# Performance work log

Measured on AMD Instinct MI355X. Metric: run time of the kernel, lower is better.

Reference implementation:

```python
"""Hybrid interleaved backbone for a flow-matching / diffusion generator over latent tokens.

Four consecutive post-norm (DeepNorm) layers. Layer i uses token mixer (i mod 4):
  0: bidirectional multi-scale retention (RetNet, chunkwise-recurrent form)
  1: 2-D neighbourhood attention on the 64-wide latent grid (NATTEN style, relative-position bias)
  2: multi-head latent attention with low-rank KV and decoupled 2-D axial rotary key (DeepSeek-V3 style)
  3: bidirectional HGRN2 gated linear recurrence with state expansion (chunkwise form)
Each mixer is followed by a SwiGLU channel mixer. Every sub-layer is adaLN-modulated
(shift/scale/gate from SiLU(c) for latent tokens, SiLU(c_ctx) for context tokens).
The context is an un-noised prefix passing through the same weights; it reads only itself,
latent tokens read context + latent.

Inputs:  x (BATCH, SEQ, D_MODEL), c (BATCH, D_MODEL), ctx (BATCH, CTX_LEN, D_MODEL), c_ctx (D_MODEL,)
Output:  latent stream (BATCH, SEQ, D_MODEL)
"""
import jax, jax.numpy as jnp
from jax import lax
import numpy as np

D_MODEL = 1024
BATCH = 4
SEQ = 8192
DEPTH = 4

GRID_W = 64
CTX_LEN = 256
N_MIXERS = 4
D_FF = -(-8 * D_MODEL // (3 * 256)) * 256
DEEPNORM_ALPHA = (2 * DEPTH) ** 0.25
DEEPNORM_BETA = (8 * DEPTH) ** -0.25
LN_EPS = 1e-5
RMS_EPS = 1e-6
ROPE_BASE = 10000.0
CHUNK = 64
NEG_INF = -1e30

RET_HEADS = 4
RET_DK = D_MODEL // RET_HEADS
RET_DV = 2 * RET_DK
NA_HEADS = 16
NA_DH = D_MODEL // NA_HEADS
NA_WIN_ROWS = 8
NA_WIN_COLS = 16
NA_QBLOCK_W = 16
NA_BAND_W = NA_QBLOCK_W + NA_WIN_COLS
MLA_HEADS = 16
MLA_NOPE = 64
MLA_ROPE = 32
MLA_V = 64
MLA_Q_LORA = 512
MLA_KV_LORA = 256
MLA_QBLOCK = 128
HG_EXPAND = 128
HG_HEADS = D_MODEL // HG_EXPAND
HG_DI = D_MODEL // HG_HEADS
HG_FDIM = HG_HEADS * HG_EXPAND


def layer_norm(x, g, b):
    xf = x.astype(jnp.float32)
    xc = xf - jnp.mean(xf, -1, keepdims=True)
    var = jnp.mean(xc * xc, -1, keepdims=True)
    return (xc * lax.rsqrt(var + LN_EPS) * g.astype(jnp.float32) + b.astype(jnp.float32)).astype(x.dtype)


def rms_norm(x, g=None):
    xf = x.astype(jnp.float32)
    y = xf * lax.rsqrt(jnp.mean(xf * xf, -1, keepdims=True) + RMS_EPS)
    if g is not None:
        y = y * g.astype(jnp.float32)
    return y.astype(x.dtype)


def modulate(h, shift, scale):
    return h * (1 + scale) + shift


def axial_rope(n_tokens, rot_dim):
    t = jnp.arange(n_tokens)
    rows = (t // GRID_W).astype(jnp.float32)
    cols = (t % GRID_W).astype(jnp.float32)
    n_freq = rot_dim // 4
    inv = ROPE_BASE ** (-jnp.arange(n_freq, dtype=jnp.float32) / n_freq)
    ang = jnp.concatenate([rows[:, None] * inv, cols[:, None] * inv], -1)
    return jnp.cos(ang)[:, None, :], jnp.sin(ang)[:, None, :]


def apply_rope(x, cos, sin):
    x1, x2 = jnp.split(x.astype(jnp.float32), 2, axis=-1)
    return jnp.concatenate([x1 * cos - x2 * sin, x1 * sin + x2 * cos], -1).astype(x.dtype)


def chunk_gla(q, k, v, log_f, s0):
    '''Chunkwise form of S_t = diag(f_t) S_{t-1} + k_t v_t^T, o_t = S_t^T q_t.
    q, k, log_f: (B, H, L, dk); v: (B, H, L, dv); s0: (B, H, dk, dv). Returns o (B,H,L,dv), S_L.'''
    B, H, L, dk = q.shape
    dv = v.shape[-1]
    n = L // CHUNK

    def to_chunks(a):
        return a.astype(jnp.float32).reshape(B, H, n, CHUNK, a.shape[-1]).transpose(2, 0, 1, 3, 4)

    mask = jnp.tril(jnp.ones((CHUNK, CHUNK), bool))

    def step(S, inp):
        qi, ki, vi, gi = inp
        b = jnp.cumsum(gi, axis=-2)
        b_last = b[..., -1:, :]
        q_d = qi * jnp.exp(b)
        att = jnp.where(mask, jnp.einsum('bhtk,bhsk->bhts', q_d, ki * jnp.exp(-b)), 0.0)
        o = jnp.einsum('bhts,bhsv->bhtv', att, vi) + jnp.einsum('bhtk,bhkv->bhtv', q_d, S)
        S_new = jnp.exp(b_last[..., 0, :])[..., None] * S + jnp.einsum('bhsk,bhsv->bhkv', ki * jnp.exp(b_last - b), vi)
        return S_new, o

    S_fin, oc = lax.scan(step, s0, (to_chunks(q), to_chunks(k), to_chunks(v), to_chunks(log_f)))
    return oc.transpose(1, 2, 0, 3, 4).reshape(B, H, L, dv), S_fin


def bidirectional_scan(ctx_terms, lat_terms):
    '''Each terms tuple: (q, k_fwd, k_bwd, v, logf_fwd, logf_bwd) in (B, H, n, .) layout.
    Context: one scan per direction from a zero state. Latent: each direction starts from
    the final context state of that direction. Outputs of the two directions are summed.'''
    qc, kcf, kcb, vc, gcf, gcb = ctx_terms
    ql, klf, klb, vl, glf, glb = lat_terms
    B, H, _, dk = qc.shape
    s0 = jnp.zeros((B, H, dk, vc.shape[-1]), jnp.float32)
    flip = lambda t: jnp.flip(t, axis=2)
    o_cf, s_cf = chunk_gla(qc, kcf, vc, gcf, s0)
    o_cb, s_cb = chunk_gla(flip(qc), flip(kcb), flip(vc), flip(gcb), s0)
    o_lf, _ = chunk_gla(ql, klf, vl, glf, s_cf)
    o_lb, _ = chunk_gla(flip(ql), flip(klb), flip(vl), flip(glb), s_cb)
    return o_cf + flip(o_cb), o_lf + flip(o_lb)


def retention_mixer(a_ctx, a_lat, w_in, decay_param, w_out, want_ctx):
    B, L, _ = a_lat.shape
    hk, hv = RET_HEADS * RET_DK, RET_HEADS * RET_DV
    log_gamma = -jnp.exp(decay_param.astype(jnp.float32))

    def project(a, rope):
        n = a.shape[1]
        q, k, v, g = jnp.split(a @ w_in, [hk, 2 * hk, 2 * hk + hv], axis=-1)
        q = q.reshape(B, n, RET_HEADS, RET_DK)
        k = k.reshape(B, n, RET_HEADS, RET_DK)
        if rope is not None:
            q, k = apply_rope(q, *rope), apply_rope(k, *rope)
        k = k * RET_DK ** -0.5
        v = v.reshape(B, n, RET_HEADS, RET_DV)
        decay = lambda lg: jnp.broadcast_to(lg[None, :, None, None], (B, RET_HEADS, n, RET_DK))
        qh, kh, vh = (t.transpose(0, 2, 1, 3) for t in (q, k, v))
        return (qh, kh, kh, vh, decay(log_gamma[0]), decay(log_gamma[1])), g

    ctx_terms, g_ctx = project(a_ctx, None)
    lat_terms, g_lat = project(a_lat, axial_rope(L, RET_DK))
    o_ctx, o_lat = bidirectional_scan(ctx_terms, lat_terms)

    def readout(o, g):
        n = o.shape[2]
        y = rms_norm(o).transpose(0, 2, 1, 3).reshape(B, n, hv).astype(g.dtype)
        return (jax.nn.silu(g) * y) @ w_out

    return (readout(o_ctx, g_ctx) if want_ctx else None), readout(o_lat, g_lat)


def neighbourhood_mixer(a_ctx, a_lat, w_qkv, rpb, w_out, want_ctx):
    B, L, _ = a_lat.shape
    Lc = a_ctx.shape[1]
    rows = L // GRID_W
    wr = min(NA_WIN_ROWS, rows)
    scale = NA_DH ** -0.5
    q, k, v = jnp.split(a_lat @ w_qkv, 3, axis=-1)
    grid = lambda t: t.reshape(B, rows, GRID_W, NA_HEADS, NA_DH)
    q, k, v = grid(q * scale), grid(k), grid(v)
    qc, kc, vc = (t.reshape(B, Lc, NA_HEADS, NA_DH) for t in jnp.split(a_ctx @ w_qkv, 3, axis=-1))

    n_cb = GRID_W // NA_QBLOCK_W
    band0 = np.clip(np.arange(n_cb) * NA_QBLOCK_W - NA_WIN_COLS // 2, 0, GRID_W - NA_BAND_W)
    kcol = band0[:, None] + np.arange(NA_BAND_W)
    qcol = np.arange(GRID_W).reshape(n_cb, NA_QBLOCK_W)
    wstart = np.clip(qcol - NA_WIN_COLS // 2, 0, GRID_W - NA_WIN_COLS)
    kc3 = kcol[:, None, :]
    col_ok = (kc3 >= wstart[..., None]) & (kc3 < wstart[..., None] + NA_WIN_COLS)
    c_idx = np.clip(kc3 - qcol[..., None] + NA_WIN_COLS - 1, 0, 2 * NA_WIN_COLS - 2)

    def row(r):
        rs = jnp.clip(r - wr // 2, 0, rows - wr)
        qr = lax.dynamic_index_in_dim(q, r, axis=1, keepdims=False).reshape(B, n_cb, NA_QBLOCK_W, NA_HEADS, NA_DH)
        kb = lax.dynamic_slice_in_dim(k, rs, wr, axis=1)[:, :, kcol]
        vb = lax.dynamic_slice_in_dim(v, rs, wr, axis=1)[:, :, kcol]
        r_idx = rs + jnp.arange(wr) - r + NA_WIN_ROWS - 1
        bias = rpb[:, r_idx[None, None, :, None], c_idx[:, :, None, :]]
        s_lat = jnp.einsum('bnqhd,brnkhd->bhnqrk', qr, kb).astype(jnp.float32) + bias[None].astype(jnp.float32)
        s_lat = jnp.where(col_ok[:, :, None, :], s_lat, NEG_INF).reshape(B, NA_HEADS, n_cb, NA_QBLOCK_W, wr * NA_BAND_W)
        s_ctx = jnp.einsum('bnqhd,bchd->bhnqc', qr, kc).astype(jnp.float32)
        p = jax.nn.softmax(jnp.concatenate([s_lat, s_ctx], -1), -1).astype(v.dtype)
        p_lat = p[..., :wr * NA_BAND_W].reshape(B, NA_HEADS, n_cb, NA_QBLOCK_W, wr, NA_BAND_W)
        o = jnp.einsum('bhnqrk,brnkhd->bnqhd', p_lat, vb) + jnp.einsum('bhnqc,bchd->bnqhd', p[..., wr * NA_BAND_W:], vc)
        return o.reshape(B, GRID_W, NA_HEADS * NA_DH)

    o_lat = lax.map(row, jnp.arange(rows)).transpose(1, 0, 2, 3).reshape(B, L, NA_HEADS * NA_DH)
    y_ctx = None
    if want_ctx:
        s = jnp.einsum('bqhd,bkhd->bhqk', qc * scale, kc).astype(jnp.float32)
        p = jax.nn.softmax(s, -1).astype(vc.dtype)
        y_ctx = jnp.einsum('bhqk,bkhd->bqhd', p, vc).reshape(B, Lc, NA_HEADS * NA_DH) @ w_out
    return y_ctx, o_lat @ w_out


def mla_mixer(a_ctx, a_lat, w_down, q_norm, kv_norm, w_uq, w_ukv, w_out, want_ctx):
    B, L, _ = a_lat.shape
    scale = (MLA_NOPE + MLA_ROPE) ** -0.5

    def project(a, rope):
        n = a.shape[1]
        cq, ckv, kr = jnp.split(a @ w_down, [MLA_Q_LORA, MLA_Q_LORA + MLA_KV_LORA], axis=-1)
        q = (rms_norm(cq, q_norm) @ w_uq).reshape(B, n, MLA_HEADS, MLA_NOPE + MLA_ROPE)
        kv = (rms_norm(ckv, kv_norm) @ w_ukv).reshape(B, n, MLA_HEADS, MLA_NOPE + MLA_V)
        q_nope, q_rope = jnp.split(q, [MLA_NOPE], axis=-1)
        k_nope, v = jnp.split(kv, [MLA_NOPE], axis=-1)
        kr = kr[:, :, None, :]
        if rope is not None:
            q_rope, kr = apply_rope(q_rope, *rope), apply_rope(kr, *rope)
        q = jnp.concatenate([q_nope, q_rope], -1) * scale
        k = jnp.concatenate([k_nope, jnp.broadcast_to(kr, (B, n, MLA_HEADS, MLA_ROPE))], -1)
        return q, k, v

    qc, kc, vc = project(a_ctx, None)
    ql, kl, vl = project(a_lat, axial_rope(L, MLA_ROPE))
    k_all = jnp.concatenate([kc, kl], axis=1)
    v_all = jnp.concatenate([vc, vl], axis=1)

    def attend(qb, keys, vals):
        s = jnp.einsum('bqhd,bkhd->bhqk', qb, keys).astype(jnp.float32)
        p = jax.nn.softmax(s, -1).astype(vals.dtype)
        return jnp.einsum('bhqk,bkhd->bqhd', p, vals)

    nb = L // MLA_QBLOCK
    qblocks = ql.reshape(B, nb, MLA_QBLOCK, MLA_HEADS, MLA_NOPE + MLA_ROPE).transpose(1, 0, 2, 3, 4)
    o = lax.map(lambda qb: attend(qb, k_all, v_all), qblocks)
    o_lat = o.transpose(1, 0, 2, 3, 4).reshape(B, L, MLA_HEADS * MLA_V)
    y_ctx = attend(qc, kc, vc).reshape(B, -1, MLA_HEADS * MLA_V) @ w_out if want_ctx else None
    return y_ctx, o_lat @ w_out


def hgrn2_mixer(a_ctx, a_lat, w_in, lower_bounds, norm_g, w_out, layer_idx, want_ctx):
    B = a_lat.shape[0]
    lb_soft = jax.nn.softmax(lower_bounds.astype(jnp.float32), axis=0)
    lb = (jnp.cumsum(lb_soft, axis=0) - lb_soft[0])[layer_idx]

    def project(a):
        n = a.shape[1]
        q, f_f, f_b, i, g = jnp.split(a @ w_in, [HG_FDIM, 2 * HG_FDIM, 3 * HG_FDIM, 3 * HG_FDIM + HG_HEADS * HG_DI], axis=-1)
        heads = lambda t, d: t.reshape(B, n, HG_HEADS, d).transpose(0, 2, 1, 3)
        q = heads(jax.nn.silu(q), HG_EXPAND) * HG_EXPAND ** -0.5

        def gate(f):
            forget = lb + (1 - lb) * jax.nn.sigmoid(f.astype(jnp.float32))
            return heads(1 - forget, HG_EXPAND), heads(jnp.log(forget), HG_EXPAND)

        kf, gf = gate(f_f)
        kb, gb = gate(f_b)
        return (q, kf, kb, heads(i, HG_DI), gf, gb), g

    ctx_terms, g_ctx = project(a_ctx)
    lat_terms, g_lat = project(a_lat)
    o_ctx, o_lat = bidirectional_scan(ctx_terms, lat_terms)

    def readout(o, g):
        n = o.shape[2]
        y = rms_norm(o, norm_g).transpose(0, 2, 1, 3).reshape(B, n, HG_HEADS * HG_DI).astype(g.dtype)
        return (y * jax.nn.silu(g)) @ w_out

    return (readout(o_ctx, g_ctx) if want_ctx else None), readout(o_lat, g_lat)


def swiglu(a, w13, w2):
    gate, up = jnp.split(a @ w13, 2, axis=-1)
    return (jax.nn.silu(gate) * up) @ w2


def setup_inputs(seed: int = 0) -> dict:
    key = jax.random.key(seed)
    ks = iter(jax.random.split(key, 32))
    nrm = lambda shape, std: std * jax.random.normal(next(ks), shape, jnp.float32)
    D, F, beta = D_MODEL, D_FF, DEEPNORM_BETA
    ret_decay_base = jnp.log(-jnp.log1p(-(2.0 ** (-5.0 - jnp.arange(RET_HEADS, dtype=jnp.float32)))))
    return {
        'x': nrm((BATCH, SEQ, D), 1.0),
        'c': nrm((BATCH, D), 1.0),
        'ctx': nrm((BATCH, CTX_LEN, D), 1.0),
        'c_ctx': nrm((D,), 1.0),
        'ada_w': nrm((DEPTH, D, 6 * D), D ** -0.5),
        'ada_b': nrm((DEPTH, 6 * D), 0.01),
        'ln_g': 1.0 + nrm((DEPTH, 2, D), 0.01),
        'ln_b': nrm((DEPTH, 2, D), 0.01),
        'ffn_w13': nrm((DEPTH, D, 2 * F), D ** -0.5),
        'ffn_w2': nrm((DEPTH, F, D), beta * F ** -0.5),
        'ret_w_in': nrm((D, 2 * RET_HEADS * RET_DK + 2 * RET_HEADS * RET_DV), D ** -0.5),
        'ret_decay': ret_decay_base[None, :] + nrm((2, RET_HEADS), 0.01),
        'ret_w_out': nrm((RET_HEADS * RET_DV, D), beta * (RET_HEADS * RET_DV) ** -0.5),
        'na_w_qkv': nrm((D, 3 * NA_HEADS * NA_DH), D ** -0.5),
        'na_rpb': nrm((NA_HEADS, 2 * NA_WIN_ROWS - 1, 2 * NA_WIN_COLS - 1), 0.02),
        'na_w_out': nrm((NA_HEADS * NA_DH, D), beta * (NA_HEADS * NA_DH) ** -0.5),
        'mla_w_down': nrm((D, MLA_Q_LORA + MLA_KV_LORA + MLA_ROPE), D ** -0.5),
        'mla_q_norm': 1.0 + nrm((MLA_Q_LORA,), 0.01),
        'mla_kv_norm': 1.0 + nrm((MLA_KV_LORA,), 0.01),
        'mla_w_uq': nrm((MLA_Q_LORA, MLA_HEADS * (MLA_NOPE + MLA_ROPE)), MLA_Q_LORA ** -0.5),
        'mla_w_ukv': nrm((MLA_KV_LORA, MLA_HEADS * (MLA_NOPE + MLA_V)), MLA_KV_LORA ** -0.5),
        'mla_w_out': nrm((MLA_HEADS * MLA_V, D), beta * (MLA_HEADS * MLA_V) ** -0.5),
        'hg_w_in': nrm((D, 3 * HG_FDIM + 2 * HG_HEADS * HG_DI), D ** -0.5),
        'hg_lower_bounds': nrm((DEPTH, HG_FDIM), 0.1),
        'hg_norm_g': 1.0 + nrm((HG_DI,), 0.01),
        'hg_w_out': nrm((HG_HEADS * HG_DI, D), beta * (HG_HEADS * HG_DI) ** -0.5),
    }


def reference(x, c, ctx, c_ctx, ada_w, ada_b, ln_g, ln_b, ffn_w13, ffn_w2,
              ret_w_in, ret_decay, ret_w_out,
              na_w_qkv, na_rpb, na_w_out,
              mla_w_down, mla_q_norm, mla_kv_norm, mla_w_uq, mla_w_ukv, mla_w_out,
              hg_w_in, hg_lower_bounds, hg_norm_g, hg_w_out):
    h_lat, h_ctx = x, ctx
    cond_lat = jax.nn.silu(c)[:, None, :]
    cond_ctx = jax.nn.silu(c_ctx)[None, None, :]
    for i in range(DEPTH):
        want_ctx = i < DEPTH - 1
        m_lat = jnp.split(cond_lat @ ada_w[i] + ada_b[i], 6, axis=-1)
        m_ctx = jnp.split(cond_ctx @ ada_w[i] + ada_b[i], 6, axis=-1)
        a_lat = modulate(h_lat, m_lat[0], m_lat[1])
        a_ctx = modulate(h_ctx, m_ctx[0], m_ctx[1])
        kind = i % N_MIXERS
        if kind == 0:
            y_ctx, y_lat = retention_mixer(a_ctx, a_lat, ret_w_in, ret_decay, ret_w_out, want_ctx)
        elif kind == 1:
            y_ctx, y_lat = neighbourhood_mixer(a_ctx, a_lat, na_w_qkv, na_rpb, na_w_out, want_ctx)
        elif kind == 2:
            y_ctx, y_lat = mla_mixer(a_ctx, a_lat, mla_w_down, mla_q_norm, mla_kv_norm, mla_w_uq, mla_w_ukv, mla_w_out, want_ctx)
        else:
            y_ctx, y_lat = hgrn2_mixer(a_ctx, a_lat, hg_w_in, hg_lower_bounds, hg_norm_g, hg_w_out, i, want_ctx)
        h_lat = layer_norm(DEEPNORM_ALPHA * h_lat + m_lat[2] * y_lat, ln_g[i, 0], ln_b[i, 0])
        f_lat = swiglu(modulate(h_lat, m_lat[3], m_lat[4]), ffn_w13[i], ffn_w2[i])
        h_lat = layer_norm(DEEPNORM_ALPHA * h_lat + m_lat[5] * f_lat, ln_g[i, 1], ln_b[i, 1])
        if want_ctx:
            h_ctx = layer_norm(DEEPNORM_ALPHA * h_ctx + m_ctx[2] * y_ctx, ln_g[i, 0], ln_b[i, 0])
            f_ctx = swiglu(modulate(h_ctx, m_ctx[3], m_ctx[4]), ffn_w13[i], ffn_w2[i])
            h_ctx = layer_norm(DEEPNORM_ALPHA * h_ctx + m_ctx[5] * f_ctx, ln_g[i, 1], ln_b[i, 1])
    return h_lat
```

## Files before the change

### kernel.hip

```cpp
#include <hip/hip_runtime.h>
#include <hip/hip_cooperative_groups.h>
#include <cstdio>
#include <cstdint>
namespace cg = cooperative_groups;

#define DI __device__ __forceinline__
DI int tid_() { int t = threadIdx.x; asm volatile("" : "+v"(t)); return t; }
typedef unsigned short bf16_t;
typedef short bf16x8 __attribute__((ext_vector_type(8)));
typedef short s16x4 __attribute__((ext_vector_type(4)));
typedef float f32x4 __attribute__((ext_vector_type(4)));
typedef float f32x16 __attribute__((ext_vector_type(16)));
typedef unsigned u32x4 __attribute__((ext_vector_type(4)));
typedef unsigned u32x2 __attribute__((ext_vector_type(2)));

constexpr int NTHR = 512;
constexpr int T_ALL = 33792, PB = 8448, LC = 256, LL = 8192, DM = 1024, FF = 2816;
constexpr float ALPHA = 1.681792830507429f;
constexpr float LOG2E = 1.4426950408889634f;
constexpr size_t MiB = 1048576;

struct Params {
  const float *x, *c, *ctx, *cctx, *ada_w, *ada_b, *ln_g, *ln_b, *w13, *w2;
  const float *ret_w_in, *ret_decay, *ret_w_out, *na_w_qkv, *na_rpb, *na_w_out;
  const float *mla_w_down, *mla_q_norm, *mla_kv_norm, *mla_w_uq, *mla_w_ukv, *mla_w_out;
  const float *hg_w_in, *hg_lb, *hg_norm_g, *hg_w_out;
  float* out; char* ws;
};

constexpr size_t OFF_MODS = 0;
constexpr size_t OFF_TABR = 512 * 1024;
constexpr size_t OFF_TABM = OFF_TABR + 65536;
constexpr size_t OFF_LBV = OFF_TABM + 8192;
constexpr size_t OFF_RS = OFF_LBV + 4096;
constexpr size_t OFF_BAR = 896 * 1024;
constexpr size_t OFF_HCTX = 1 * MiB;
constexpr size_t OFF_A = 5 * MiB;
constexpr size_t OFF_W0 = 71 * MiB;
constexpr size_t OFF_BIG = 104 * MiB;
constexpr size_t OFF_WR = OFF_BIG;
constexpr size_t OFF_S = 180 * MiB;
constexpr size_t WS_NEED = 512 * MiB;
constexpr size_t W0_RETIN = OFF_W0, W0_RETOUT = W0_RETIN + (size_t)6144 * 1024 * 2, W0_W13 = W0_RETOUT + (size_t)1024 * 2048 * 2, W0_W2 = W0_W13 + (size_t)5632 * 1024 * 2;
constexpr size_t SZ_W13 = (size_t)5632 * 1024 * 2, SZ_W2 = (size_t)1024 * 2816 * 2, SZ_SQ = (size_t)1024 * 1024 * 2;
constexpr size_t W1_QKV = OFF_WR, W1_OUT = W1_QKV + (size_t)3072 * 1024 * 2, W1_W13 = W1_OUT + SZ_SQ, W1_W2 = W1_W13 + SZ_W13;
constexpr size_t W2_DOWN = W1_W2 + SZ_W2, W2_UQ = W2_DOWN + (size_t)1024 * 1024 * 2, W2_UKV = W2_UQ + (size_t)1536 * 512 * 2, W2_OUT = W2_UKV + (size_t)2048 * 256 * 2, W2_W13 = W2_OUT + SZ_SQ, W2_W2 = W2_W13 + SZ_W13;
constexpr size_t W3_IN = W2_W2 + SZ_W2, W3_OUT = W3_IN + (size_t)5120 * 1024 * 2, W3_W13 = W3_OUT + SZ_SQ, W3_W2 = W3_W13 + SZ_W13, W3_END = W3_W2 + SZ_W2;
static_assert(W3_END <= OFF_S, "rest weights overflow");
static_assert(W0_W2 + SZ_W2 <= OFF_BIG, "W0 overflow");
constexpr size_t SZ_T2048 = (size_t)T_ALL * 2048 * 2, SZ_T1024 = (size_t)T_ALL * 1024 * 2;
constexpr size_t R_QK = OFF_BIG, R_V = R_QK + SZ_T2048, R_O = R_V + SZ_T2048;
static_assert(R_O + SZ_T2048 <= WS_NEED, "retention overflow");
constexpr size_t N_Q = OFF_S, N_K = N_Q + SZ_T1024, N_VT = N_K + SZ_T1024;
constexpr size_t M_D0 = OFF_S, M_Q = M_D0 + (size_t)T_ALL * 1024 * 2, M_K = M_Q + (size_t)T_ALL * 1536 * 2, M_VT = M_K + (size_t)T_ALL * 1536 * 2;
static_assert(M_VT + SZ_T1024 <= WS_NEED, "mla overflow");
constexpr size_t H_P = OFF_S;
static_assert(H_P + (size_t)T_ALL * 5120 * 2 <= WS_NEED, "hgrn overflow");
constexpr size_t F_U = OFF_S;

typedef float f32x2 __attribute__((ext_vector_type(2)));
typedef __bf16 bf16x2_t __attribute__((ext_vector_type(2)));
DI unsigned pk2(float lo, float hi) { const f32x2 v = {lo, hi}; const bf16x2_t r = __builtin_convertvector(v, bf16x2_t); return __builtin_bit_cast(unsigned, r); }
DI float bflo(unsigned u) { return __uint_as_float(u << 16); }
DI float bfhi(unsigned u) { return __uint_as_float(u & 0xffff0000u); }
DI float bf2f(bf16_t v) { return __uint_as_float(((unsigned)v) << 16); }
DI bf16_t f2bf(float x) { return (bf16_t)(pk2(x, 0.f) & 0xffffu); }
DI float siluf(float x) { return x / (1.f + __expf(-x)); }
DI f32x4 mfma16(bf16x8 a, bf16x8 b, f32x4 c) { return __builtin_amdgcn_mfma_f32_16x16x32_bf16(a, b, c, 0, 0, 0); }
DI f32x16 mfma32(bf16x8 a, bf16x8 b, f32x16 c) { return __builtin_amdgcn_mfma_f32_32x32x16_bf16(a, b, c, 0, 0, 0); }
DI bf16x8 cat44(s16x4 lo, s16x4 hi) { return __builtin_shufflevector(lo, hi, 0, 1, 2, 3, 4, 5, 6, 7); }
DI bf16x8 pack8(float a0, float a1, float a2, float a3, float a4, float a5, float a6, float a7) {
  u32x4 p; p.x = pk2(a0, a1); p.y = pk2(a2, a3); p.z = pk2(a4, a5); p.w = pk2(a6, a7); return __builtin_bit_cast(bf16x8, p);
}
DI int clampi(int v, int lo, int hi) { return v < lo ? lo : (v > hi ? hi : v); }
DI float* hrow(float* hlat, float* hctx, int t) { const int b = t / PB, p = t - b * PB; return p < LC ? hctx + (size_t)(b * LC + p) * DM : hlat + (size_t)(b * LL + p - LC) * DM; }
DI const float* hrowc(const float* hlat, const float* hctx, int t) { const int b = t / PB, p = t - b * PB; return p < LC ? hctx + (size_t)(b * LC + p) * DM : hlat + (size_t)(b * LL + p - LC) * DM; }
DI int modvec(int t) { const int b = t / PB, p = t - b * PB; return p < LC ? 4 : b; }

template <int MODE> DI int srccol(int n) {
  if (MODE == 0) return n;
  if (MODE == 1) { const int c = n >> 5, s = (n >> 4) & 1, i = n & 15; return s * FF + 16 * c + i; }
  if (MODE == 2) { if (n >= 2048) return n; const int w = n & 255, j = w >> 1, s = w & 1; return (n & ~255) + s * 128 + j; }
  if (MODE == 3) { const int h = n / 96, w = n - h * 96; if (w < 64) return n; const int wp = w - 64, j = wp >> 1, s = wp & 1; return h * 96 + 64 + s * 16 + j; }
  if (MODE == 4) { if (n < 1024) return (n >> 6) * 128 + (n & 63); const int m = n - 1024; return (m >> 6) * 128 + 64 + (m & 63); }
  if (MODE == 5) return n < 800 ? n : -1;
  return n;
}
template <int MODE>
DI void convert_w(const float* __restrict__ src, int Nsrc, int K, bf16_t* __restrict__ dst, int Ndst, const float* __restrict__ kscale, float* ldsf) {
  const int tid = threadIdx.x, tn = Ndst / 64, tk = K / 64;
  for (int tile = blockIdx.x; tile < tn * tk; tile += gridDim.x) {
    const int n0 = (tile % tn) * 64, k0 = (tile / tn) * 64;
    __syncthreads();
    for (int e = tid; e < 4096; e += NTHR) {
      const int kk = e >> 6, nn = e & 63, sc = srccol<MODE>(n0 + nn);
      float v = sc >= 0 ? src[(size_t)(k0 + kk) * Nsrc + sc] : 0.f;
      if (kscale) v *= kscale[k0 + kk];
      ldsf[kk * 65 + nn] = v;
    }
    __syncthreads();
    { const int nn = tid >> 3, kc = tid & 7; const float* lp = ldsf + (kc * 8) * 65 + nn;
      u32x4 o; o.x = pk2(lp[0], lp[65]); o.y = pk2(lp[130], lp[195]); o.z = pk2(lp[260], lp[325]); o.w = pk2(lp[390], lp[455]);
      *(u32x4*)(dst + (size_t)(n0 + nn) * K + k0 + kc * 8) = o; }
  }
}

DI void ada_phase(const Params& p, float* ldsf) {
  const int tid = threadIdx.x, lane = tid & 63, w = tid >> 6;
  float* mods = (float*)(p.ws + OFF_MODS);
  __syncthreads();
  for (int e = tid; e < 5120; e += NTHR) { const int mv = e >> 10, k = e & 1023; const float cv = mv < 4 ? p.c[mv * 1024 + k] : p.cctx[k]; ldsf[e] = siluf(cv); }
  __syncthreads();
  float* red = ldsf + 5120;
  for (int item = blockIdx.x; item < 4 * 96; item += gridDim.x) {
    const int i = item / 96, n0 = (item % 96) * 64;
    const float* wp = p.ada_w + (size_t)i * 1024 * 6144 + n0 + lane;
    float a0 = 0.f, a1 = 0.f, a2 = 0.f, a3 = 0.f, a4 = 0.f;
#pragma unroll 8
    for (int kk = 0; kk < 128; ++kk) { const int k = w * 128 + kk; const float wv = wp[(size_t)k * 6144];
      a0 += ldsf[k] * wv; a1 += ldsf[1024 + k] * wv; a2 += ldsf[2048 + k] * wv; a3 += ldsf[3072 + k] * wv; a4 += ldsf[4096 + k] * wv; }
    red[(w * 5 + 0) * 64 + lane] = a0; red[(w * 5 + 1) * 64 + lane] = a1; red[(w * 5 + 2) * 64 + lane] = a2; red[(w * 5 + 3) * 64 + lane] = a3; red[(w * 5 + 4) * 64 + lane] = a4;
    __syncthreads();
    if (tid < 320) { const int mv = tid >> 6; float s = 0.f;
#pragma unroll
      for (int ww = 0; ww < 8; ++ww) s += red[(ww * 5 + mv) * 64 + lane];
      mods[(size_t)(i * 5 + mv) * 6144 + n0 + lane] = s + p.ada_b[i * 6144 + n0 + lane]; }
    __syncthreads();
  }
}
DI void tables_phase(const Params& p) {
  const int gt = blockIdx.x * NTHR + threadIdx.x, gn = gridDim.x * NTHR;
  float2* tabR = (float2*)(p.ws + OFF_TABR); float2* tabM = (float2*)(p.ws + OFF_TABM); float* lbv = (float*)(p.ws + OFF_LBV);
  for (int e = gt; e < 128 * 64; e += gn) { const int v = e >> 6, i = e & 63; const float inv = powf(10000.f, -(float)i / 64.f); const float ang = (float)v * inv; tabR[e] = make_float2(cosf(ang), sinf(ang)); }
  for (int e = gt; e < 128 * 8; e += gn) { const int v = e >> 3, i = e & 7; const float inv = powf(10000.f, -(float)i / 8.f); const float ang = (float)v * inv; tabM[e] = make_float2(cosf(ang), sinf(ang)); }
  for (int e = gt; e < 1024; e += gn) { const float l0 = p.hg_lb[e], l1 = p.hg_lb[1024 + e], l2 = p.hg_lb[2048 + e], l3 = p.hg_lb[3072 + e];
    const float mx = fmaxf(fmaxf(l0, l1), fmaxf(l2, l3)); const float e0 = expf(l0 - mx), e1 = expf(l1 - mx), e2 = expf(l2 - mx), e3 = expf(l3 - mx);
    lbv[e] = (e1 + e2 + e3) / (e0 + e1 + e2 + e3); }
}

DI void modulate_phase(const Params& p, const float* slat, const float* sctx, int layer) {
  const float* mods = (const float*)(p.ws + OFF_MODS); bf16_t* a = (bf16_t*)(p.ws + OFF_A);
  const int gt = blockIdx.x * NTHR + threadIdx.x, gn = gridDim.x * NTHR;
  for (int e = gt; e < T_ALL * 128; e += gn) {
    const int t = e >> 7, c0 = (e & 127) * 8; const float* s = hrowc(slat, sctx, t) + c0; const float* m = mods + (size_t)(layer * 5 + modvec(t)) * 6144;
    const f32x4 x0 = *(const f32x4*)s, x1 = *(const f32x4*)(s + 4), sh0 = *(const f32x4*)(m + c0), sh1 = *(const f32x4*)(m + c0 + 4), sc0 = *(const f32x4*)(m + 1024 + c0), sc1 = *(const f32x4*)(m + 1024 + c0 + 4);
    const f32x4 y0 = x0 * (1.f + sc0) + sh0, y1 = x1 * (1.f + sc1) + sh1;
    u32x4 o; o.x = pk2(y0[0], y0[1]); o.y = pk2(y0[2], y0[3]); o.z = pk2(y1[0], y1[1]); o.w = pk2(y1[2], y1[3]);
    *(u32x4*)(a + (size_t)t * 1024 + c0) = o;
  }
}
DI void ln_phase(const Params& p, int lnlayer, int lnidx, int ml, int js, bool write_a) {
  const float* mods = (const float*)(p.ws + OFF_MODS); bf16_t* a = (bf16_t*)(p.ws + OFF_A); float* hctx = (float*)(p.ws + OFF_HCTX);
  const int tid = threadIdx.x, lane = tid & 63, gw = blockIdx.x * 8 + (tid >> 6), nw = gridDim.x * 8;
  const float* gp = p.ln_g + (size_t)(lnlayer * 2 + lnidx) * 1024; const float* bp = p.ln_b + (size_t)(lnlayer * 2 + lnidx) * 1024;
  for (int t = gw; t < T_ALL; t += nw) {
    float* hr = hrow(p.out, hctx, t);
    f32x4 v[4]; float s = 0.f;
#pragma unroll
    for (int i = 0; i < 4; ++i) { v[i] = *(const f32x4*)(hr + i * 256 + lane * 4); s += (v[i][0] + v[i][1]) + (v[i][2] + v[i][3]); }
#pragma unroll
    for (int o = 1; o < 64; o <<= 1) s += __shfl_xor(s, o);
    const float mean = s * (1.f / 1024.f); float q = 0.f;
#pragma unroll
    for (int i = 0; i < 4; ++i) { v[i] = v[i] - mean; q += (v[i][0] * v[i][0] + v[i][1] * v[i][1]) + (v[i][2] * v[i][2] + v[i][3] * v[i][3]); }
#pragma unroll
    for (int o = 1; o < 64; o <<= 1) q += __shfl_xor(q, o);
    const float rstd = rsqrtf(q * (1.f / 1024.f) + 1e-5f);
    const float* m = mods + (size_t)(ml * 5 + modvec(t)) * 6144 + (size_t)js * 1024;
#pragma unroll
    for (int i = 0; i < 4; ++i) { const int c0 = i * 256 + lane * 4;
      const f32x4 y = v[i] * rstd * *(const f32x4*)(gp + c0) + *(const f32x4*)(bp + c0);
      *(f32x4*)(hr + c0) = y;
      if (write_a) { const f32x4 z = y * (1.f + *(const f32x4*)(m + 1024 + c0)) + *(const f32x4*)(m + c0); u32x2 o; o.x = pk2(z[0], z[1]); o.y = pk2(z[2], z[3]); *(u32x2*)(a + (size_t)t * 1024 + c0) = o; } }
  }
}

namespace pg8 {
#define PG8_LAS __attribute__((address_space(3)))
typedef unsigned short bf16_t;
typedef short bf16x8 __attribute__((ext_vector_type(8)));
typedef float f32x4 __attribute__((ext_vector_type(4)));
typedef unsigned u32x4 __attribute__((ext_vector_type(4)));
constexpr int BM = 256, BK = 64, HALF = 128, HTB = HALF * BK * 2  , STAGE_BYTES = 8 * HTB, NXCD = 8, WGM = 8;

__host__ __device__ __forceinline__ int lds_byte(int r, int c) { const int st = (r >> 4) * 2 + (c >> 5), rr = r & 15, cc = c & 31, ob = rr * 64 + cc * 2; return st * 1024 + (ob ^ (((ob >> 9) & 1) << 5)); }
__host__ __device__ __forceinline__ void stage_rc(int b, int& R, int& C) { const int st = b / 1024, sb = b % 1024, swz = sb ^ (((sb >> 9) & 1) << 5); R = (st >> 1) * 16 + swz / 64; C = (st & 1) * 32 + (swz % 64) / 2; }
__host__ __device__ __forceinline__ int perm32(int rho) { const int n = rho >> 4, i = rho & 15; return 8 * (i >> 2) + 4 * n + (i & 3); }

struct Unit { int pm, pn; };
struct Gemm { const bf16_t* A; const bf16_t* Bt; int M, N, K; };

struct StaticOrder {
    int nM, nN, nwg, G, c;
    __host__ __device__ void init(int M, int N, int G_, int c_) { nM = M / BM; nN = N / BM; nwg = nM * nN; G = G_; c = c_; }
    __host__ __device__ bool next(int i, Unit& u) const {
        const long L = (long)i * G + c; if (L >= nwg) return false;
        int wgid = (int)L; { const int q = nwg / NXCD, r = nwg % NXCD, xcd = wgid % NXCD, off = wgid / NXCD; wgid = (xcd < r ? xcd * (q + 1) : r * (q + 1) + (xcd - r) * q) + off; }
        const int nig = WGM * nN, gid = wgid / nig, fm = gid * WGM, gsz = (nM - fm) < WGM ? (nM - fm) : WGM;
        u.pm = fm + ((wgid % nig) % gsz); u.pn = (wgid % nig) / gsz; return true;
    }
    __device__ __forceinline__ void a_ready(const Unit&) const {}
    __device__ __forceinline__ void done(const Unit&) const {}
};
template <class Epi, class Sched, bool ALIGN_EPI = false, bool SP2 = false>
__device__ __forceinline__ void gemm_phase(PG8_LAS unsigned char* lds, const Gemm g, const Sched& S, const Epi& E) {
    const int tid = tid_(), wid = __builtin_amdgcn_readfirstlane(tid >> 6), lane = tid & 63, wr = wid >> 2, wc = wid & 3, fr = lane & 15, fq = lane >> 4;
    const int K = g.K, nt = K / BK;
    unsigned voffA[2], voffB[2];
#pragma unroll
    for (int i = 0; i < 2; ++i) { int R, C; stage_rc(tid * 16 + i * 8192, R, C); const int Rb = Epi::PERM ? ((R & ~31) + perm32(R & 31)) : R;
        voffA[i] = (unsigned)(R * K + C) * 2u; voffB[i] = (unsigned)(Rb * K + C) * 2u; }
    const size_t kstep = (size_t)(BK * 2);
    const size_t hstep = (size_t)HALF * K * 2;
    const size_t tstep = 2 * hstep;
    const unsigned ldsw = (unsigned)wid * 1024u;
    const int aoff = lds_byte(wr * 64 + fr, fq * 8), boff = lds_byte(wc * 32 + fr, fq * 8);
#define PG8_SA(b, h) (((b) * 2 + (h)) * HTB)
#define PG8_SB(b, h) ((4 + (b) * 2 + (h)) * HTB)
#define PG8_STAGE(bufoff, gbase, voff) do { _Pragma("unroll") for (int _i = 0; _i < 2; ++_i) \
        __builtin_amdgcn_global_load_lds((const unsigned*)((const char*)(gbase) + (voff)[_i]), (PG8_LAS unsigned*)(lds + (bufoff) + ldsw + _i * 8192), 16, 0, 0); } while (0)
#define PG8_LDA(dst, b, h) do { _Pragma("unroll") for (int m = 0; m < 4; ++m) _Pragma("unroll") for (int k = 0; k < 2; ++k) dst[m][k] = *(const PG8_LAS bf16x8*)(lds + PG8_SA(b, h) + aoff + m * 2048 + k * 1024); } while (0)
#define PG8_LDB(dst, b, h) do { _Pragma("unroll") for (int n = 0; n < 2; ++n) _Pragma("unroll") for (int k = 0; k < 2; ++k) dst[n][k] = *(const PG8_LAS bf16x8*)(lds + PG8_SB(b, h) + boff + n * 2048 + k * 1024); } while (0)
#define PG8_MMA(ai, bj, At, Bt) do { __builtin_amdgcn_s_setprio(1); _Pragma("unroll") for (int m = 0; m < 4; ++m) _Pragma("unroll") for (int n = 0; n < 2; ++n) _Pragma("unroll") for (int k = 0; k < 2; ++k) \
        acc[ai][bj][m][n] = __builtin_amdgcn_mfma_f32_16x16x32_bf16(Bt[n][k], At[m][k], acc[ai][bj][m][n], 0, 0, 0); __builtin_amdgcn_s_setprio(0); } while (0)
#define PG8_WAIT_V(n) asm volatile("s_waitcnt vmcnt(" #n ")" ::: "memory")
#define PG8_WAIT_L(n) asm volatile("s_waitcnt lgkmcnt(" #n ")" ::: "memory")
#define PG8_BAR __builtin_amdgcn_s_barrier()
#define PG8_SCHED __builtin_amdgcn_sched_barrier(0)
    Unit cur, nxt; int ui = 0;
    if (!S.next(0, cur)) return;
    f32x4 acc[2][2][4][2];
#pragma unroll
    for (int a = 0; a < 2; ++a)
#pragma unroll
        for (int b = 0; b < 2; ++b)
#pragma unroll
            for (int m = 0; m < 4; ++m)
#pragma unroll
                for (int n = 0; n < 2; ++n) acc[a][b][m][n] = (f32x4){0.f, 0.f, 0.f, 0.f};
    bf16x8 At[4][2], B0[2][2], B1[2][2];
    const char* cA = (const char*)g.A + (size_t)cur.pm * tstep; const char* cB = (const char*)g.Bt + (size_t)cur.pn * tstep;
    S.a_ready(cur);
    if constexpr (SP2) {
        PG8_STAGE(PG8_SB(0, 0), cB, voffB); PG8_STAGE(PG8_SB(0, 1), cB + hstep, voffB); PG8_STAGE(PG8_SA(0, 0), cA, voffA); PG8_STAGE(PG8_SA(0, 1), cA + hstep, voffA);
        if (wr == 1) PG8_BAR;
        PG8_WAIT_V(2); PG8_BAR;
        PG8_STAGE(PG8_SB(1, 0), cB + kstep, voffB); PG8_STAGE(PG8_SA(1, 0), cA + kstep, voffA); PG8_STAGE(PG8_SB(1, 1), cB + hstep + kstep, voffB);
        PG8_WAIT_V(6); PG8_BAR;
    } else {
        PG8_STAGE(PG8_SB(0, 0), cB, voffB); PG8_STAGE(PG8_SA(0, 0), cA, voffA); PG8_STAGE(PG8_SB(0, 1), cB + hstep, voffB); PG8_STAGE(PG8_SA(0, 1), cA + hstep, voffA);
        if (wr == 1) PG8_BAR;
        PG8_WAIT_V(4); PG8_BAR;
        PG8_STAGE(PG8_SB(1, 0), cB + kstep, voffB); PG8_STAGE(PG8_SA(1, 0), cA + kstep, voffA); PG8_STAGE(PG8_SB(1, 1), cB + hstep + kstep, voffB);
        PG8_WAIT_V(6); PG8_BAR;
    }
    for (;;) {
        const bool has_next = S.next(ui + 1, nxt);
        const char* nA = has_next ? (const char*)g.A + (size_t)nxt.pm * tstep : cA; const char* nB = has_next ? (const char*)g.Bt + (size_t)nxt.pn * tstep : cB;
        for (int t = 0; t < nt; t += 2) {
            const bool last = (t == nt - 2);
            const char* a1 = cA + (size_t)(t + 1) * kstep;
            const char* a2 = last ? nA : cA + (size_t)(t + 2) * kstep; const char* b2 = last ? nB : cB + (size_t)(t + 2) * kstep;
            const char* a3 = a2 + kstep; const char* b3 = b2 + kstep;
            if (last && has_next) S.a_ready(nxt);
            if constexpr (SP2) {
            PG8_LDB(B0, 0, 0); PG8_LDB(B1, 0, 1); PG8_SCHED; PG8_LDA(At, 0, 0); PG8_STAGE(PG8_SA(1, 1), a1 + hstep, voffA);
            PG8_WAIT_V(8); PG8_WAIT_L(0); PG8_BAR; PG8_MMA(0, 0, At, B0); PG8_MMA(0, 1, At, B1); PG8_BAR; PG8_SCHED;
            PG8_LDA(At, 0, 1); PG8_STAGE(PG8_SB(0, 0), b2, voffB); PG8_STAGE(PG8_SB(0, 1), b2 + hstep, voffB); PG8_STAGE(PG8_SA(0, 0), a2, voffA);
            PG8_WAIT_V(8); PG8_WAIT_L(0); PG8_BAR; PG8_MMA(1, 0, At, B0); PG8_MMA(1, 1, At, B1); PG8_BAR; PG8_SCHED;
            PG8_LDB(B0, 1, 0); PG8_LDB(B1, 1, 1); PG8_SCHED; PG8_LDA(At, 1, 0); PG8_STAGE(PG8_SA(0, 1), a2 + hstep, voffA);
            PG8_WAIT_V(8); PG8_WAIT_L(0); PG8_BAR; PG8_MMA(0, 0, At, B0); PG8_MMA(0, 1, At, B1); PG8_BAR; PG8_SCHED;
            PG8_LDA(At, 1, 1); PG8_STAGE(PG8_SB(1, 0), b3, voffB); PG8_STAGE(PG8_SB(1, 1), b3 + hstep, voffB); PG8_STAGE(PG8_SA(1, 0), a3, voffA);
            PG8_WAIT_V(8); PG8_WAIT_L(0); PG8_BAR; PG8_MMA(1, 0, At, B0); PG8_MMA(1, 1, At, B1); PG8_BAR; PG8_SCHED;
            } else {
            PG8_LDB(B0, 0, 0); PG8_SCHED; PG8_LDA(At, 0, 0); PG8_STAGE(PG8_SA(1, 1), a1 + hstep, voffA);
            PG8_WAIT_L(8); PG8_BAR; PG8_WAIT_L(0); PG8_MMA(0, 0, At, B0); PG8_BAR; PG8_SCHED;
            PG8_LDB(B1, 0, 1); PG8_STAGE(PG8_SB(0, 0), b2, voffB);
            PG8_BAR; PG8_WAIT_L(0); PG8_MMA(0, 1, At, B1); PG8_BAR;
            PG8_LDA(At, 0, 1); PG8_STAGE(PG8_SA(0, 0), a2, voffA);
            PG8_BAR; PG8_WAIT_L(0); PG8_MMA(1, 0, At, B0); PG8_BAR; PG8_SCHED;
            PG8_STAGE(PG8_SB(0, 1), b2 + hstep, voffB);
            PG8_WAIT_V(6); PG8_BAR; PG8_MMA(1, 1, At, B1); PG8_BAR;
            PG8_LDB(B0, 1, 0); PG8_SCHED; PG8_LDA(At, 1, 0); PG8_STAGE(PG8_SA(0, 1), a2 + hstep, voffA);
            PG8_WAIT_L(8); PG8_BAR; PG8_WAIT_L(0); PG8_MMA(0, 0, At, B0); PG8_BAR; PG8_SCHED;
            PG8_LDB(B1, 1, 1); PG8_STAGE(PG8_SB(1, 0), b3, voffB);
            PG8_BAR; PG8_WAIT_L(0); PG8_MMA(0, 1, At, B1); PG8_BAR;
            PG8_LDA(At, 1, 1); PG8_STAGE(PG8_SA(1, 0), a3, voffA);
            PG8_BAR; PG8_WAIT_L(0); PG8_MMA(1, 0, At, B0); PG8_BAR; PG8_SCHED;
            PG8_STAGE(PG8_SB(1, 1), b3 + hstep, voffB);
            PG8_WAIT_V(6); PG8_BAR; PG8_MMA(1, 1, At, B1); PG8_BAR;
            }
        }
        if constexpr (ALIGN_EPI) { if (wr == 0) PG8_BAR; }
        if constexpr (!Epi::AFTER_DRAIN) { E(acc, cur, wr, wc, fr, fq); S.done(cur); }
        if (!has_next) break;
#pragma unroll
        for (int a = 0; a < 2; ++a)
#pragma unroll
            for (int b = 0; b < 2; ++b)
#pragma unroll
                for (int m = 0; m < 4; ++m)
#pragma unroll
                    for (int n = 0; n < 2; ++n) acc[a][b][m][n] = (f32x4){0.f, 0.f, 0.f, 0.f};
        cur = nxt; cA = nA; cB = nB; ++ui;
        if constexpr (ALIGN_EPI) { if (wr == 1) PG8_BAR; }
    }
    PG8_WAIT_V(0);
    if constexpr (!ALIGN_EPI) { if (wr == 0) PG8_BAR; }
    PG8_BAR;
    if constexpr (Epi::AFTER_DRAIN) { E.fused(acc, cur, wr, wc, fr, fq, lds, wid, lane); S.done(cur); }
#undef PG8_SA
#undef PG8_SB
#undef PG8_STAGE
#undef PG8_LDA
#undef PG8_LDB
#undef PG8_MMA
#undef PG8_WAIT_V
#undef PG8_WAIT_L
#undef PG8_BAR
#undef PG8_SCHED
}
}

template <class E4> struct EpiWrap { static constexpr bool PERM = false, AFTER_DRAIN = false; E4 e;
  DI void operator()(const f32x4 (&acc)[2][2][4][2], const pg8::Unit& u, int wr, int wc, int fr, int fq) const {
#pragma unroll
    for (int ai = 0; ai < 2; ++ai)
#pragma unroll
      for (int m = 0; m < 4; ++m) { const int row = u.pm * 256 + ai * 128 + wr * 64 + m * 16 + fr;
#pragma unroll
        for (int bj = 0; bj < 2; ++bj) { const int col = u.pn * 256 + bj * 128 + wc * 32 + 4 * fq;
          if constexpr (E4::PAIR) e.pair(row, ((col - 4 * fq) >> 1) + 4 * fq, acc[ai][bj][m][0], acc[ai][bj][m][1]);
          else { e(row, col, acc[ai][bj][m][0]); e(row, col + 16, acc[ai][bj][m][1]); } }
        asm volatile("" ::: "memory"); }
  } };
template <class E4>
DI void big_gemm(const bf16_t* A, const bf16_t* W, int M, int N, int K, const E4& e4, char* lds) {
  __syncthreads();
  pg8::Gemm g{A, W, M, N, K}; pg8::StaticOrder S; S.init(M, N, (int)gridDim.x, (int)blockIdx.x); EpiWrap<E4> E{e4};
  pg8::gemm_phase<EpiWrap<E4>, pg8::StaticOrder, true, true>((PG8_LAS unsigned char*)lds, g, S, E);
  __syncthreads();
}
struct GemmArgs { const bf16_t* A; int lda; const bf16_t* W; int ldw; int M, N, K; };
constexpr int LDT = 72;
template <bool TRANS, class Epi>
DI void gemm_phase(const GemmArgs g, const Epi epi, char* lds) {
  const int tid = threadIdx.x, lane = tid & 63, w = tid >> 6, wm = w & 3, wn = w >> 2, g4 = lane >> 4, l16 = lane & 15;
  const int nN = g.N / 128, ntiles = (g.M / 256) * nN, nk = g.K / 64;
  bf16_t* As = (bf16_t*)lds; bf16_t* Bs = As + 256 * LDT;
  for (int tile = blockIdx.x; tile < ntiles; tile += gridDim.x) {
    const int pm = tile / nN, pn = tile - pm * nN;
    const bf16_t* Ag = g.A + (size_t)(pm * 256) * g.lda; const bf16_t* Wg = g.W + (size_t)(pn * 128) * g.ldw;
    f32x4 acc[4][4];
#pragma unroll
    for (int i = 0; i < 4; ++i)
#pragma unroll
      for (int j = 0; j < 4; ++j) acc[i][j] = (f32x4){0.f, 0.f, 0.f, 0.f};
    u32x4 ra[4], rb[2];
#pragma unroll
    for (int i = 0; i < 4; ++i) { const int c = tid + NTHR * i; ra[i] = *(const u32x4*)(Ag + (size_t)(c >> 3) * g.lda + (c & 7) * 8); }
#pragma unroll
    for (int i = 0; i < 2; ++i) { const int c = tid + NTHR * i; rb[i] = *(const u32x4*)(Wg + (size_t)(c >> 3) * g.ldw + (c & 7) * 8); }
    for (int kt = 0; kt < nk; ++kt) {
      __syncthreads();
#pragma unroll
      for (int i = 0; i < 4; ++i) { const int c = tid + NTHR * i; *(u32x4*)(As + (c >> 3) * LDT + (c & 7) * 8) = ra[i]; }
#pragma unroll
      for (int i = 0; i < 2; ++i) { const int c = tid + NTHR * i; *(u32x4*)(Bs + (c >> 3) * LDT + (c & 7) * 8) = rb[i]; }
      __syncthreads();
      if (kt + 1 < nk) { const int k0 = (kt + 1) * 64;
#pragma unroll
        for (int i = 0; i < 4; ++i) { const int c = tid + NTHR * i; ra[i] = *(const u32x4*)(Ag + (size_t)(c >> 3) * g.lda + k0 + (c & 7) * 8); }
#pragma unroll
        for (int i = 0; i < 2; ++i) { const int c = tid + NTHR * i; rb[i] = *(const u32x4*)(Wg + (size_t)(c >> 3) * g.ldw + k0 + (c & 7) * 8); } }
#pragma unroll
      for (int ks = 0; ks < 2; ++ks) {
        bf16x8 af[4], wf[4];
#pragma unroll
        for (int i = 0; i < 4; ++i) af[i] = *(const bf16x8*)(As + (wm * 64 + i * 16 + l16) * LDT + ks * 32 + g4 * 8);
#pragma unroll
        for (int j = 0; j < 4; ++j) wf[j] = *(const bf16x8*)(Bs + (wn * 64 + j * 16 + l16) * LDT + ks * 32 + g4 * 8);
#pragma unroll
        for (int i = 0; i < 4; ++i)
#pragma unroll
          for (int j = 0; j < 4; ++j) acc[i][j] = TRANS ? mfma16(af[i], wf[j], acc[i][j]) : mfma16(wf[j], af[i], acc[i][j]);
      }
    }
    const int mb = pm * 256 + wm * 64, nb = pn * 128 + wn * 64;
    if constexpr (Epi::PAIR) {
#pragma unroll
      for (int i = 0; i < 4; ++i)
#pragma unroll
        for (int j = 0; j < 2; ++j) epi.pair(mb + i * 16 + l16, (nb >> 1) + 16 * j + 4 * g4, acc[i][2 * j], acc[i][2 * j + 1]);
    } else {
#pragma unroll
      for (int i = 0; i < 4; ++i)
#pragma unroll
        for (int j = 0; j < 4; ++j) { if (TRANS) epi(mb + i * 16 + 4 * g4, nb + j * 16 + l16, acc[i][j]); else epi(mb + i * 16 + l16, nb + j * 16 + 4 * g4, acc[i][j]); }
    }
  }
}
DI void st4bf(bf16_t* p, f32x4 v) { u32x2 o; o.x = pk2(v[0], v[1]); o.y = pk2(v[2], v[3]); *(u32x2*)p = o; }
struct EpiStore { static constexpr bool PAIR = false; bf16_t* d0; bf16_t* d1; int split, ld0, ld1; float s0;
  DI void operator()(int m, int n, f32x4 v) const { if (n < split) st4bf(d0 + (size_t)m * ld0 + n, v * s0); else st4bf(d1 + (size_t)m * ld1 + (n - split), v); } };
struct EpiVT { static constexpr bool PAIR = false; bf16_t* vt; const float* rs;
  DI void operator()(int m, int n, f32x4 v) const { const int b = m / PB, pos = m - b * PB;
    if (rs) { v[0] *= rs[2 * m + 1]; v[1] *= rs[2 * m + 3]; v[2] *= rs[2 * m + 5]; v[3] *= rs[2 * m + 7]; }
    st4bf(vt + ((size_t)(b * 1024 + n)) * PB + pos, v); } };
struct EpiResid { static constexpr bool PAIR = false; const float* slat; const float* sctx; float* dlat; float* dctx; const float* gate;
  DI void operator()(int m, int n, f32x4 v) const { const int mv = modvec(m); const f32x4 hv = *(const f32x4*)(hrowc(slat, sctx, m) + n); const f32x4 gt = *(const f32x4*)(gate + (size_t)mv * 6144 + n);
    *(f32x4*)(hrow(dlat, dctx, m) + n) = ALPHA * hv + gt * v; } };
struct EpiSwiglu { static constexpr bool PAIR = true; bf16_t* u;
  DI void pair(int m, int f, f32x4 gt, f32x4 up) const { f32x4 r; r[0] = siluf(gt[0]) * up[0]; r[1] = siluf(gt[1]) * up[1]; r[2] = siluf(gt[2]) * up[2]; r[3] = siluf(gt[3]) * up[3]; st4bf(u + (size_t)m * FF + f, r); } };
struct EpiRetQK { static constexpr bool PAIR = false; bf16_t* qk; const float2* tabR;
  DI void operator()(int m, int n, f32x4 v) const { const int b = m / PB, pp = m - b * PB;
    if (pp >= LC) { const int pos = pp - LC, row = pos >> 6, col = pos & 63; const int j0 = (n & 255) >> 1;
      const int vv = j0 < 64 ? row : col; const float2 c0 = tabR[vv * 64 + (j0 & 63)], c1 = tabR[vv * 64 + ((j0 + 1) & 63)];
      const float a0 = v[0] * c0.x - v[1] * c0.y, b0 = v[0] * c0.y + v[1] * c0.x, a1 = v[2] * c1.x - v[3] * c1.y, b1 = v[2] * c1.y + v[3] * c1.x; v = (f32x4){a0, b0, a1, b1}; }
    if (n >= 1024) v = v * 0.0625f;
    st4bf(qk + (size_t)m * 2048 + n, v); } };
struct EpiHg { static constexpr bool PAIR = false; bf16_t* ph;
  DI void operator()(int m, int n, f32x4 v) const { if (n < 1024) { v[0] = siluf(v[0]); v[1] = siluf(v[1]); v[2] = siluf(v[2]); v[3] = siluf(v[3]); v = v * 0.08838834764831845f; } st4bf(ph + (size_t)m * 5120 + n, v); } };
struct EpiMlaQ { static constexpr bool PAIR = false; bf16_t* q; const float* rs; const float2* tabM;
  DI void operator()(int m, int n, f32x4 v) const { v = v * (rs[2 * m] * 0.10206207261596577f * LOG2E); const int h = n / 96, w = n - h * 96; const int b = m / PB, pp = m - b * PB;
    if (w >= 64 && pp >= LC) { const int pos = pp - LC, row = pos >> 6, col = pos & 63; const int j0 = (w - 64) >> 1; const int vv = j0 < 8 ? row : col; const float2 c0 = tabM[vv * 8 + (j0 & 7)], c1 = tabM[vv * 8 + ((j0 + 1) & 7)];
      const float a0 = v[0] * c0.x - v[1] * c0.y, b0 = v[0] * c0.y + v[1] * c0.x, a1 = v[2] * c1.x - v[3] * c1.y, b1 = v[2] * c1.y + v[3] * c1.x; v = (f32x4){a0, b0, a1, b1}; }
    st4bf(q + (size_t)m * 1536 + n, v); } };
struct EpiMlaK { static constexpr bool PAIR = false; bf16_t* k; const float* rs;
  DI void operator()(int m, int n, f32x4 v) const { v = v * rs[2 * m + 1]; st4bf(k + (size_t)m * 1536 + (n >> 6) * 96 + (n & 63), v); } };

DI void mla_stats_phase(const Params& p) {
  const bf16_t* d0 = (const bf16_t*)(p.ws + M_D0); bf16_t* km = (bf16_t*)(p.ws + M_K); float* rs = (float*)(p.ws + OFF_RS); const float2* tabM = (const float2*)(p.ws + OFF_TABM);
  const int tid = threadIdx.x, lane = tid & 63, gw = blockIdx.x * 8 + (tid >> 6), nw = gridDim.x * 8;
  for (int t = gw; t < T_ALL; t += nw) {
    const bf16_t* r = d0 + (size_t)t * 1024;
    const u32x4 a = *(const u32x4*)(r + lane * 8); const u32x2 c = *(const u32x2*)(r + 512 + lane * 4);
    float sq = bflo(a.x) * bflo(a.x) + bfhi(a.x) * bfhi(a.x) + bflo(a.y) * bflo(a.y) + bfhi(a.y) * bfhi(a.y) + bflo(a.z) * bflo(a.z) + bfhi(a.z) * bfhi(a.z) + bflo(a.w) * bflo(a.w) + bfhi(a.w) * bfhi(a.w);
    float sk = bflo(c.x) * bflo(c.x) + bfhi(c.x) * bfhi(c.x) + bflo(c.y) * bflo(c.y) + bfhi(c.y) * bfhi(c.y);
#pragma unroll
    for (int o = 1; o < 64; o <<= 1) { sq += __shfl_xor(sq, o); sk += __shfl_xor(sk, o); }
    if (lane == 0) { rs[2 * t] = rsqrtf(sq * (1.f / 512.f) + 1e-6f); rs[2 * t + 1] = rsqrtf(sk * (1.f / 256.f) + 1e-6f); }
    if (lane < 16) { const int j = lane; float x1 = bf2f(r[768 + j]), x2 = bf2f(r[768 + 16 + j]); const int b = t / PB, pp = t - b * PB;
      if (pp >= LC) { const int pos = pp - LC, row = pos >> 6, col = pos & 63; const float2 cs = tabM[(j < 8 ? row : col) * 8 + (j & 7)]; const float o1 = x1 * cs.x - x2 * cs.y, o2 = x1 * cs.y + x2 * cs.x; x1 = o1; x2 = o2; }
      const unsigned pr = pk2(x1, x2);
#pragma unroll
      for (int h = 0; h < 16; ++h) *(unsigned*)(km + (size_t)t * 1536 + h * 96 + 64 + 2 * j) = pr; }
  }
}

constexpr int KLD = 104, VLD = 72;
DI void mla_attn_phase(const Params& p, char* lds) {
  const bf16_t* Qm = (const bf16_t*)(p.ws + M_Q); const bf16_t* Km = (const bf16_t*)(p.ws + M_K); const bf16_t* vT = (const bf16_t*)(p.ws + M_VT); bf16_t* o = (bf16_t*)(p.ws + OFF_A);
  const int tid = threadIdx.x, lane = tid & 63, w = tid >> 6, c = lane & 31, hh = lane >> 5;
  constexpr int KB = 64 * KLD, VB = 64 * VLD;
  bf16_t* Ks = (bf16_t*)lds; bf16_t* Vs = Ks + 3 * KB;
  for (int item = blockIdx.x; item < 2048 + 64; item += gridDim.x) {
    int b, h, qbase, nkt;
    if (item < 2048) { b = item >> 9; h = (item >> 5) & 15; qbase = LC + (item & 31) * 256; nkt = 132; } else { const int it = item - 2048; b = it >> 4; h = it & 15; qbase = 0; nkt = 4; }
    const size_t tokbase = (size_t)b * PB;
    const bf16_t* qp = Qm + (tokbase + qbase + w * 32 + c) * 1536 + h * 96 + hh * 8;
    bf16x8 qf[6];
#pragma unroll
    for (int ks = 0; ks < 6; ++ks) qf[ks] = *(const bf16x8*)(qp + ks * 16);
    const bf16_t* kg = Km + tokbase * 1536 + h * 96; const bf16_t* vg = vT + (size_t)(b * 16 + h) * 64 * PB;
    const int kr0 = tid / 12, kc0 = tid - kr0 * 12, e1 = tid + NTHR, kr1 = e1 / 12, kc1 = e1 - kr1 * 12; const bool k1ok = e1 < 768; const int vd = tid >> 3, vc = tid & 7;
    u32x4 rk0, rk1 = (u32x4){0, 0, 0, 0}, rv;
    auto gload = [&](int t) { const size_t key0 = (size_t)t * 64;
      rk0 = *(const u32x4*)(kg + (key0 + kr0) * 1536 + kc0 * 8); if (k1ok) rk1 = *(const u32x4*)(kg + (key0 + kr1) * 1536 + kc1 * 8); rv = *(const u32x4*)(vg + (size_t)vd * PB + key0 + vc * 8); };
    auto lstore = [&](int buf) { bf16_t* Kn = Ks + buf * KB; bf16_t* Vn = Vs + buf * VB;
      *(u32x4*)(Kn + kr0 * KLD + kc0 * 8) = rk0; if (k1ok) *(u32x4*)(Kn + kr1 * KLD + kc1 * 8) = rk1; *(u32x4*)(Vn + vd * VLD + vc * 8) = rv; };
    f32x16 oacc[2];
#pragma unroll
    for (int i = 0; i < 16; ++i) { oacc[0][i] = 0.f; oacc[1][i] = 0.f; }
    float mrow = -1e30f, lsum = 0.f;
    auto qk = [&](int buf, f32x16 (&s)[2]) { const bf16_t* Kc = Ks + buf * KB;
#pragma unroll
      for (int j = 0; j < 2; ++j) {
#pragma unroll
        for (int i = 0; i < 16; ++i) s[j][i] = 0.f;
#pragma unroll
        for (int ks = 0; ks < 6; ++ks) { const bf16x8 kf = *(const bf16x8*)(Kc + (32 * j + c) * KLD + ks * 16 + hh * 8); s[j] = mfma32(kf, qf[ks], s[j]); }
      } };
    auto smpv = [&](int buf, f32x16 (&s)[2]) { const bf16_t* Vc = Vs + buf * VB;
      float mx = s[0][0];
#pragma unroll
      for (int j = 0; j < 2; ++j)
#pragma unroll
        for (int i = 0; i < 16; ++i) mx = fmaxf(mx, s[j][i]);
      mx = fmaxf(mx, __shfl_xor(mx, 32));
      const float mnew = fmaxf(mrow, mx), alpha = __builtin_amdgcn_exp2f(mrow - mnew); mrow = mnew;
      float ps = 0.f;
#pragma unroll
      for (int j = 0; j < 2; ++j)
#pragma unroll
        for (int i = 0; i < 16; ++i) { s[j][i] = __builtin_amdgcn_exp2f(s[j][i] - mnew); ps += s[j][i]; }
      lsum = lsum * alpha + ps;
#pragma unroll
      for (int i = 0; i < 16; ++i) { oacc[0][i] *= alpha; oacc[1][i] *= alpha; }
#pragma unroll
      for (int j = 0; j < 2; ++j)
#pragma unroll
        for (int sx = 0; sx < 2; ++sx) {
          const bf16x8 pf = pack8(s[j][8 * sx], s[j][8 * sx + 1], s[j][8 * sx + 2], s[j][8 * sx + 3], s[j][8 * sx + 4], s[j][8 * sx + 5], s[j][8 * sx + 6], s[j][8 * sx + 7]);
#pragma unroll
          for (int dt = 0; dt < 2; ++dt) { const bf16_t* vp = Vc + (32 * dt + c) * VLD + 32 * j + 16 * sx + 4 * hh;
            const bf16x8 vf = cat44(*(const s16x4*)vp, *(const s16x4*)(vp + 8)); oacc[dt] = mfma32(vf, pf, oacc[dt]); }
        } };
    __syncthreads();
    gload(0); lstore(0); gload(1); lstore(1); if (nkt > 2) gload(2);
    __syncthreads();
    f32x16 sA[2], sB[2];
    qk(0, sA);
    int b0 = 0, b1 = 1, b2 = 2;
    for (int kt = 0; kt < nkt; kt += 2) {
      __syncthreads();
      if (kt + 2 < nkt) { lstore(b2); if (kt + 3 < nkt) gload(kt + 3); }
      qk(b1, sB);
      smpv(b0, sA);
      __syncthreads();
      if (kt + 3 < nkt) { lstore(b0); if (kt + 4 < nkt) gload(kt + 4); }
      if (kt + 2 < nkt) qk(b2, sA);
      smpv(b1, sB);
      { const int t0 = b0; b0 = b2; b2 = b1; b1 = t0; }
    }
    lsum += __shfl_xor(lsum, 32); const float inv = 1.f / lsum;
    bf16_t* op = o + (tokbase + qbase + w * 32 + c) * 1024 + h * 64 + 4 * hh;
#pragma unroll
    for (int dt = 0; dt < 2; ++dt)
#pragma unroll
      for (int rg = 0; rg < 4; ++rg) st4bf(op + 32 * dt + 8 * rg, (f32x4){oacc[dt][4 * rg] * inv, oacc[dt][4 * rg + 1] * inv, oacc[dt][4 * rg + 2] * inv, oacc[dt][4 * rg + 3] * inv});
  }
}

template <bool CTX>
DI void na_wave(const bf16_t* __restrict__ Q, const bf16_t* __restrict__ K, const bf16_t* __restrict__ vT, bf16_t* __restrict__ o, const float* rpb  , int b, int h, int r, int n, int lane) {
  constexpr int NT = CTX ? 16 : 32;
  const int g = lane >> 4, l16 = lane & 15; const size_t tokbase = (size_t)b * PB;
  const int qpos = CTX ? (n * 16 + l16) : (LC + r * 64 + n * 16 + l16);
  const int rs = clampi(r - 4, 0, 120), band0 = clampi(16 * n - 8, 0, 32);
  const bf16_t* qp = Q + (tokbase + qpos) * 1024 + h * 64 + g * 8;
  const bf16x8 q0 = *(const bf16x8*)qp, q1 = *(const bf16x8*)(qp + 32);
  f32x4 S[NT];
#pragma unroll
  for (int kt = 0; kt < NT; ++kt) {
    int kpos;
    if (!CTX && kt < 16) kpos = LC + (rs + (kt >> 1)) * 64 + band0 + 16 * (kt & 1) + l16; else kpos = 16 * (CTX ? kt : kt - 16) + l16;
    const bf16_t* kp = K + (tokbase + kpos) * 1024 + h * 64 + g * 8;
    f32x4 s = mfma16(*(const bf16x8*)kp, q0, (f32x4){0.f, 0.f, 0.f, 0.f}); s = mfma16(*(const bf16x8*)(kp + 32), q1, s);
    if (!CTX && kt < 16) { const int qcol = 16 * n + l16, wstart = clampi(qcol - 8, 0, 48); const float* bp = rpb + (rs + (kt >> 1) - r + 7) * 31;
#pragma unroll
      for (int rr = 0; rr < 4; ++rr) { const int kcol = band0 + 16 * (kt & 1) + 4 * g + rr; const bool ok = kcol >= wstart && kcol < wstart + 16;
        s[rr] = ok ? (s[rr] + bp[clampi(kcol - qcol + 15, 0, 30)]) * LOG2E : -1e30f; } }
    else s = s * LOG2E;
    S[kt] = s;
  }
  float mx = S[0][0];
#pragma unroll
  for (int kt = 0; kt < NT; ++kt) mx = fmaxf(fmaxf(fmaxf(mx, S[kt][0]), fmaxf(S[kt][1], S[kt][2])), S[kt][3]);
  mx = fmaxf(mx, __shfl_xor(mx, 16)); mx = fmaxf(mx, __shfl_xor(mx, 32));
  float ls = 0.f;
#pragma unroll
  for (int kt = 0; kt < NT; ++kt)
#pragma unroll
    for (int rr = 0; rr < 4; ++rr) { S[kt][rr] = __builtin_amdgcn_exp2f(S[kt][rr] - mx); ls += S[kt][rr]; }
  ls += __shfl_xor(ls, 16); ls += __shfl_xor(ls, 32);
  f32x4 O[4];
#pragma unroll
  for (int dt = 0; dt < 4; ++dt) O[dt] = (f32x4){0.f, 0.f, 0.f, 0.f};
  const bf16_t* vb = vT + ((size_t)(b * 16 + h) * 64 + l16) * PB;
#pragma unroll
  for (int kk = 0; kk < NT / 2; ++kk) {
    int pos0;
    if (!CTX && kk < 8) pos0 = LC + (rs + kk) * 64 + band0 + 4 * g; else pos0 = 32 * (CTX ? kk : kk - 8) + 4 * g;
    const bf16x8 pf = pack8(S[2 * kk][0], S[2 * kk][1], S[2 * kk][2], S[2 * kk][3], S[2 * kk + 1][0], S[2 * kk + 1][1], S[2 * kk + 1][2], S[2 * kk + 1][3]);
#pragma unroll
    for (int dt = 0; dt < 4; ++dt) { const bf16_t* vp = vb + (size_t)(dt * 16) * PB + pos0; const bf16x8 vf = cat44(*(const s16x4*)vp, *(const s16x4*)(vp + 16)); O[dt] = mfma16(vf, pf, O[dt]); }
  }
  const float inv = 1.f / ls; bf16_t* op = o + (tokbase + qpos) * 1024 + h * 64 + 4 * g;
#pragma unroll
  for (int dt = 0; dt < 4; ++dt) st4bf(op + 16 * dt, O[dt] * inv);
}
DI void na_attn_phase(const Params& p, char* lds) {
  const bf16_t* Q = (const bf16_t*)(p.ws + N_Q); const bf16_t* K = (const bf16_t*)(p.ws + N_K); const bf16_t* vT = (const bf16_t*)(p.ws + N_VT); bf16_t* o = (bf16_t*)(p.ws + OFF_A);
  float* rl = (float*)lds; const int tid = threadIdx.x, lane = tid & 63, w = tid >> 6;
  __syncthreads();
  for (int e = tid; e < 16 * 465; e += NTHR) rl[e] = p.na_rpb[e];
  __syncthreads();
  for (int item = blockIdx.x; item < 4096 + 128; item += gridDim.x) {
    if (item < 4096) { const int hhf = item & 1, n = (item >> 1) & 3, r = (item >> 3) & 127, b = item >> 10; const int h = hhf * 8 + w; na_wave<false>(Q, K, vT, o, rl + h * 465, b, h, r, n, lane); }
    else { const int it = item - 4096; const int hhf = it & 1, qb = (it >> 1) & 15, b = it >> 5; const int h = hhf * 8 + w; na_wave<true>(Q, K, vT, o, rl + h * 465, b, h, 0, qb, lane); }
  }
}

template <int DK> struct ScanLds { static constexpr int QLD = DK + 8, TLD = 72;
  static constexpr int OFF_QD = 0, OFF_KD = OFF_QD + 64 * QLD * 2, OFF_VT = OFF_KD + 64 * QLD * 2, OFF_ATT = OFF_VT + 64 * TLD * 2, OFF_ST = OFF_ATT + 64 * TLD * 2, OFF_EB = OFF_ST + 64 * QLD * 2, OFF_QS = OFF_EB + DK * 4, TOTAL = OFF_QS + 4 * DK * 4; };
DI int scan_pos(int dir, int i, int tl) { if (dir == 0) return i * 64 + tl; return i < 4 ? 255 - (i * 64 + tl) : 8447 - ((i - 4) * 64 + tl); }
DI bf16x8 gather8(const bf16_t* p, int stride) {
  const unsigned a0 = p[0], a1 = p[stride], a2 = p[2 * stride], a3 = p[3 * stride], a4 = p[4 * stride], a5 = p[5 * stride], a6 = p[6 * stride], a7 = p[7 * stride];
  u32x4 r; r.x = a0 | (a1 << 16); r.y = a2 | (a3 << 16); r.z = a4 | (a5 << 16); r.w = a6 | (a7 << 16); return __builtin_bit_cast(bf16x8, r);
}

template <int DK, bool HG>
DI void scan_phase(const Params& p, char* lds) {
  typedef ScanLds<DK> L;
  bf16_t* Qd = (bf16_t*)(lds + L::OFF_QD); bf16_t* Kd = (bf16_t*)(lds + L::OFF_KD); bf16_t* Vt = (bf16_t*)(lds + L::OFF_VT);
  bf16_t* Att = (bf16_t*)(lds + L::OFF_ATT); bf16_t* St = (bf16_t*)(lds + L::OFF_ST); float* eb = (float*)(lds + L::OFF_EB); float* qs = (float*)(lds + L::OFF_QS);
  constexpr int QLD = L::QLD, TLD = L::TLD, KT = DK / 16 / 8;
  const int tid = tid_(), lane = tid & 63, w = tid >> 6, g4 = lane >> 4, l16 = lane & 15;
  const int nitems = HG ? 128 : 256;
  const float* lbv = (const float*)(p.ws + OFF_LBV);
  for (int item = blockIdx.x; item < nitems; item += gridDim.x) {
    int b, h, sl, dir; if (HG) { sl = item & 1; h = (item >> 1) & 7; b = (item >> 4) & 3; dir = item >> 6; } else { sl = item & 7; h = (item >> 3) & 3; b = (item >> 5) & 3; dir = item >> 7; }
    const size_t tokbase = (size_t)b * PB;
    const bf16_t *qsrc, *ksrc, *vsrc; int ldq, ldv; bf16_t *octx, *olat; int ldo;
    if (HG) { const bf16_t* ph = (const bf16_t*)(p.ws + H_P); qsrc = ph + h * 128; ksrc = ph + 1024 + dir * 1024 + h * 128; vsrc = ph + 3072 + h * 128 + sl * 64; ldq = 5120; ldv = 5120; ldo = 1024;
      octx = (bf16_t*)(p.ws + (dir ? OFF_W0 : OFF_A)) + tokbase * 1024 + h * 128 + sl * 64; olat = octx + (size_t)LC * 1024; }
    else { const bf16_t* qk = (const bf16_t*)(p.ws + R_QK); qsrc = qk + h * 256; ksrc = qk + 1024 + h * 256; vsrc = (const bf16_t*)(p.ws + R_V) + h * 512 + sl * 64; ldq = 2048; ldv = 2048; ldo = 2048;
      if (dir == 0) { octx = (bf16_t*)(p.ws + R_O) + tokbase * 2048 + h * 512 + sl * 64; olat = octx + (size_t)LC * 2048; }
      else { octx = (bf16_t*)(p.ws + OFF_HCTX) + (size_t)b * LC * 2048 + h * 512 + sl * 64; olat = (bf16_t*)p.out + (size_t)b * LL * 2048 + h * 512 + sl * 64; } }
    float lg = 0.f; if (!HG) lg = -__expf(p.ret_decay[dir * 4 + h]);
    float lb = 0.f; if (HG) lb = lbv[h * 128 + (tid & 127)];
    f32x4 sacc[KT][4];
#pragma unroll
    for (int a = 0; a < KT; ++a)
#pragma unroll
      for (int v = 0; v < 4; ++v) sacc[a][v] = (f32x4){0.f, 0.f, 0.f, 0.f};
    u32x4 rq[4], rk[4], rvv; unsigned short rf[16], rqq[16]; float bl[16], qv[16], kv[16];
    const int vtl = tid & 63, vvc = tid >> 6;
    auto issue = [&](int i) {
      if (HG) { const int k = tid & 127, qt = tid >> 7;
#pragma unroll
        for (int j = 0; j < 16; ++j) { const size_t row = tokbase + scan_pos(dir, i, qt * 16 + j); rf[j] = ksrc[row * ldq + k]; rqq[j] = qsrc[row * ldq + k]; } }
      else {
#pragma unroll
        for (int it = 0; it < 4; ++it) { const int e = tid + NTHR * it, tl = e >> 5, kc = e & 31; const size_t row = tokbase + scan_pos(dir, i, tl); rq[it] = *(const u32x4*)(qsrc + row * ldq + kc * 8); rk[it] = *(const u32x4*)(ksrc + row * ldq + kc * 8); } }
      { const size_t row = tokbase + scan_pos(dir, i, vtl); rvv = *(const u32x4*)(vsrc + row * ldv + vvc * 8); }
    };
    auto prep = [&]() {
      const int k = tid & 127, qt = tid >> 7; float run = 0.f;
#pragma unroll
      for (int j = 0; j < 16; ++j) { const float f = bf2f(rf[j]); qv[j] = bf2f(rqq[j]); const float sg = 1.f / (1.f + __expf(-f)); const float fg = lb + (1.f - lb) * sg; kv[j] = 1.f - fg; run += __logf(fg); bl[j] = run; }
      qs[qt * DK + k] = run;
    };
    __syncthreads();
    issue(0); if (HG) prep();
    __syncthreads();
    for (int i = 0; i < 132; ++i) {
      if (HG) { const int k = tid & 127, qt = tid >> 7; float off = 0.f;
#pragma unroll
        for (int q = 0; q < 3; ++q) if (q < qt) off += qs[q * DK + k];
        if (qt == 3) eb[k] = __expf(off + bl[15]);
#pragma unroll
        for (int j = 0; j < 16; ++j) { const int tl = qt * 16 + j; const float bb = bl[j] + off; Qd[tl * QLD + k] = f2bf(qv[j] * __expf(bb)); Kd[tl * QLD + k] = f2bf(kv[j] * __expf(-bb)); } }
      else {
        if (tid < DK) eb[tid] = __expf(64.f * lg);
#pragma unroll
        for (int it = 0; it < 4; ++it) { const int e = tid + NTHR * it, tl = e >> 5, kc = e & 31; const u32x4 qr = rq[it], kr = rk[it];
          const float eq = __expf((float)(tl + 1) * lg), ek = __expf(-(float)(tl + 1) * lg);
          u32x4 qo, ko; qo.x = pk2(bflo(qr.x) * eq, bfhi(qr.x) * eq); qo.y = pk2(bflo(qr.y) * eq, bfhi(qr.y) * eq); qo.z = pk2(bflo(qr.z) * eq, bfhi(qr.z) * eq); qo.w = pk2(bflo(qr.w) * eq, bfhi(qr.w) * eq);
          ko.x = pk2(bflo(kr.x) * ek, bfhi(kr.x) * ek); ko.y = pk2(bflo(kr.y) * ek, bfhi(kr.y) * ek); ko.z = pk2(bflo(kr.z) * ek, bfhi(kr.z) * ek); ko.w = pk2(bflo(kr.w) * ek, bfhi(kr.w) * ek);
          *(u32x4*)(Qd + tl * QLD + kc * 8) = qo; *(u32x4*)(Kd + tl * QLD + kc * 8) = ko; } }
      { bf16_t* vt = Vt + (vvc * 8) * TLD + vtl; const u32x4 vr = rvv;
        vt[0] = (bf16_t)(vr.x & 0xffff); vt[TLD] = (bf16_t)(vr.x >> 16); vt[2 * TLD] = (bf16_t)(vr.y & 0xffff); vt[3 * TLD] = (bf16_t)(vr.y >> 16);
        vt[4 * TLD] = (bf16_t)(vr.z & 0xffff); vt[5 * TLD] = (bf16_t)(vr.z >> 16); vt[6 * TLD] = (bf16_t)(vr.w & 0xffff); vt[7 * TLD] = (bf16_t)(vr.w >> 16); }
#pragma unroll
      for (int a = 0; a < KT; ++a) { const int ki = w * KT + a;
#pragma unroll
        for (int vi = 0; vi < 4; ++vi) st4bf(St + (16 * vi + l16) * QLD + 16 * ki + 4 * g4, sacc[a][vi]); }
      __syncthreads();
      if (i + 1 < 132) issue(i + 1);
#pragma unroll
      for (int u = 0; u < 2; ++u) { const int id = 2 * w + u, ti = id >> 2, si = id & 3; f32x4 d = (f32x4){0.f, 0.f, 0.f, 0.f};
        if (si <= ti) {
#pragma unroll
          for (int ks = 0; ks < DK / 32; ++ks) { const bf16x8 kf = *(const bf16x8*)(Kd + (16 * si + l16) * QLD + ks * 32 + g4 * 8), qf = *(const bf16x8*)(Qd + (16 * ti + l16) * QLD + ks * 32 + g4 * 8); d = mfma16(kf, qf, d); } }
        const int t = 16 * ti + l16, s0 = 16 * si + 4 * g4;
#pragma unroll
        for (int rr = 0; rr < 4; ++rr) if (s0 + rr > t) d[rr] = 0.f;
        st4bf(Att + t * TLD + s0, d); }
      __syncthreads();
#pragma unroll
      for (int u = 0; u < 2; ++u) { const int id = 2 * w + u, vi = id >> 2, ti = id & 3; f32x4 d = (f32x4){0.f, 0.f, 0.f, 0.f};
#pragma unroll
        for (int ks = 0; ks < 2; ++ks) { const bf16x8 xf = *(const bf16x8*)(Vt + (16 * vi + l16) * TLD + ks * 32 + g4 * 8), yf = *(const bf16x8*)(Att + (16 * ti + l16) * TLD + ks * 32 + g4 * 8); d = mfma16(xf, yf, d); }
#pragma unroll
        for (int ks = 0; ks < DK / 32; ++ks) { const bf16x8 xf = *(const bf16x8*)(St + (16 * vi + l16) * QLD + ks * 32 + g4 * 8), yf = *(const bf16x8*)(Qd + (16 * ti + l16) * QLD + ks * 32 + g4 * 8); d = mfma16(xf, yf, d); }
        const int pos = scan_pos(dir, i, 16 * ti + l16); bf16_t* op = (pos < LC ? octx + (size_t)pos * ldo : olat + (size_t)(pos - LC) * ldo) + 16 * vi + 4 * g4;
        st4bf(op, d); }
#pragma unroll
      for (int a = 0; a < KT; ++a) { const int ki = w * KT + a;
#pragma unroll
        for (int ks = 0; ks < 2; ++ks) { const bf16x8 xf = gather8(Kd + (ks * 32 + g4 * 8) * QLD + 16 * ki + l16, QLD);
#pragma unroll
          for (int vi = 0; vi < 4; ++vi) { const bf16x8 yf = *(const bf16x8*)(Vt + (16 * vi + l16) * TLD + ks * 32 + g4 * 8); sacc[a][vi] = mfma16(xf, yf, sacc[a][vi]); } }
        const f32x4 e4 = *(const f32x4*)(eb + 16 * ki + 4 * g4);
#pragma unroll
        for (int vi = 0; vi < 4; ++vi) sacc[a][vi] = sacc[a][vi] * e4; }
      if (HG && i + 1 < 132) prep();
      __syncthreads();
    }
  }
}

DI float bsum2(unsigned a, unsigned b, float& lo, float& hi) { lo = bflo(a) + bflo(b); hi = bfhi(a) + bfhi(b); return lo * lo + hi * hi; }
DI void ret_readout_phase(const Params& p) {
  bf16_t* O = (bf16_t*)(p.ws + R_O); const bf16_t* G = (const bf16_t*)(p.ws + R_QK);
  const int tid = threadIdx.x, lane = tid & 63, gw = blockIdx.x * 8 + (tid >> 6), nw = gridDim.x * 8;
  for (int t = gw; t < T_ALL; t += nw) {
    const int b = t / PB, pp = t - b * PB;
    const bf16_t* ob = (pp < LC ? (const bf16_t*)(p.ws + OFF_HCTX) + (size_t)(b * LC + pp) * 2048 : (const bf16_t*)p.out + (size_t)(b * LL + pp - LC) * 2048) + lane * 32;
    bf16_t* op = O + (size_t)t * 2048 + lane * 32; const bf16_t* gp = G + (size_t)t * 2048 + lane * 32;
    float ov[32]; u32x4 gv[4]; float sq = 0.f;
#pragma unroll
    for (int i = 0; i < 4; ++i) { const u32x4 x = *(const u32x4*)(op + i * 8), y = *(const u32x4*)(ob + i * 8); gv[i] = *(const u32x4*)(gp + i * 8);
      sq += bsum2(x.x, y.x, ov[8 * i], ov[8 * i + 1]) + bsum2(x.y, y.y, ov[8 * i + 2], ov[8 * i + 3]) + bsum2(x.z, y.z, ov[8 * i + 4], ov[8 * i + 5]) + bsum2(x.w, y.w, ov[8 * i + 6], ov[8 * i + 7]); }
    sq += __shfl_xor(sq, 1); sq += __shfl_xor(sq, 2); sq += __shfl_xor(sq, 4); sq += __shfl_xor(sq, 8);
    const float rstd = rsqrtf(sq * (1.f / 512.f) + 1e-6f);
#pragma unroll
    for (int i = 0; i < 4; ++i) { u32x4 r;
      r.x = pk2(siluf(bflo(gv[i].x)) * ov[8 * i] * rstd, siluf(bfhi(gv[i].x)) * ov[8 * i + 1] * rstd); r.y = pk2(siluf(bflo(gv[i].y)) * ov[8 * i + 2] * rstd, siluf(bfhi(gv[i].y)) * ov[8 * i + 3] * rstd);
      r.z = pk2(siluf(bflo(gv[i].z)) * ov[8 * i + 4] * rstd, siluf(bfhi(gv[i].z)) * ov[8 * i + 5] * rstd); r.w = pk2(siluf(bflo(gv[i].w)) * ov[8 * i + 6] * rstd, siluf(bfhi(gv[i].w)) * ov[8 * i + 7] * rstd);
      *(u32x4*)(op + i * 8) = r; }
  }
}
DI void hg_readout_phase(const Params& p) {
  bf16_t* O = (bf16_t*)(p.ws + OFF_A); const bf16_t* OB = (const bf16_t*)(p.ws + OFF_W0); const bf16_t* ph = (const bf16_t*)(p.ws + H_P);
  const int tid = threadIdx.x, lane = tid & 63, gw = blockIdx.x * 8 + (tid >> 6), nw = gridDim.x * 8;
  for (int t = gw; t < T_ALL; t += nw) {
    bf16_t* op = O + (size_t)t * 1024 + lane * 16; const bf16_t* ob = OB + (size_t)t * 1024 + lane * 16; const bf16_t* gp = ph + (size_t)t * 5120 + 4096 + lane * 16; const float* ng = p.hg_norm_g + (lane & 7) * 16;
    float ov[16]; u32x4 gv[2]; float sq = 0.f;
#pragma unroll
    for (int i = 0; i < 2; ++i) { const u32x4 x = *(const u32x4*)(op + i * 8), y = *(const u32x4*)(ob + i * 8); gv[i] = *(const u32x4*)(gp + i * 8);
      sq += bsum2(x.x, y.x, ov[8 * i], ov[8 * i + 1]) + bsum2(x.y, y.y, ov[8 * i + 2], ov[8 * i + 3]) + bsum2(x.z, y.z, ov[8 * i + 4], ov[8 * i + 5]) + bsum2(x.w, y.w, ov[8 * i + 6], ov[8 * i + 7]); }
    sq += __shfl_xor(sq, 1); sq += __shfl_xor(sq, 2); sq += __shfl_xor(sq, 4);
    const float rstd = rsqrtf(sq * (1.f / 128.f) + 1e-6f);
#pragma unroll
    for (int i = 0; i < 2; ++i) { u32x4 r; const float* n8 = ng + i * 8;
      r.x = pk2(siluf(bflo(gv[i].x)) * ov[8 * i] * rstd * n8[0], siluf(bfhi(gv[i].x)) * ov[8 * i + 1] * rstd * n8[1]); r.y = pk2(siluf(bflo(gv[i].y)) * ov[8 * i + 2] * rstd * n8[2], siluf(bfhi(gv[i].y)) * ov[8 * i + 3] * rstd * n8[3]);
      r.z = pk2(siluf(bflo(gv[i].z)) * ov[8 * i + 4] * rstd * n8[4], siluf(bfhi(gv[i].z)) * ov[8 * i + 5] * rstd * n8[5]); r.w = pk2(siluf(bflo(gv[i].w)) * ov[8 * i + 6] * rstd * n8[6], siluf(bfhi(gv[i].w)) * ov[8 * i + 7] * rstd * n8[7]);
      *(u32x4*)(op + i * 8) = r; }
  }
}

#define XB_TMO      128
#define XB_XCNT(j)  (256  + 64 * (j))
#define XB_XSUB(j)  (1280 + 64 * (j))
#define XB_XGEN(j)  (2304 + 64 * (j))
#define XB_TOP      3328
#define XB_TOPGEN   3392
#define XCD_BAR_WORDS 3456
#define XB_SPIN_CAP (1u << 23)
#define LAS PG8_LAS

__device__ __forceinline__ unsigned xb_ld(unsigned* p)              { return __hip_atomic_load(p, __ATOMIC_RELAXED, __HIP_MEMORY_SCOPE_AGENT); }
__device__ __forceinline__ unsigned xb_add(unsigned* p, unsigned v) { return __hip_atomic_fetch_add(p, v, __ATOMIC_RELAXED, __HIP_MEMORY_SCOPE_AGENT); }
__device__ __forceinline__ unsigned xb_xcc_id() { return (unsigned)__builtin_amdgcn_s_getreg((3 << 11) | 20) & 0xFu; }
#define XB_SPIN(cond, bar) do { unsigned _sp = 0; while (cond) { __builtin_amdgcn_s_sleep(1); \
    if ((++_sp & 255u) == 0u) { if (xb_ld(&(bar)[XB_TMO])) break; if (_sp > XB_SPIN_CAP) { atomicAdd(&(bar)[XB_TMO], 1u); break; } } } } while (0)

struct XcdBarrier {
    unsigned* bar; unsigned x;
    volatile LAS unsigned* st;
};

__device__ __forceinline__ XcdBarrier xcd_barrier_post(unsigned* bar, volatile LAS unsigned* st) {
    XcdBarrier b; b.bar = bar; b.x = xb_xcc_id(); b.st = st;
    if (threadIdx.x == 0) (void)xb_add(&bar[XB_XCNT(b.x)], 1u);
    return b;
}
__device__ __forceinline__ void xcd_barrier_complete(unsigned* bar, unsigned x, unsigned& nloc, unsigned& nx) {
    const unsigned G = gridDim.x * gridDim.y * gridDim.z;
    unsigned sum, cnt, mine, sp = 0u;
    for (;;) {
        sum = 0u; cnt = 0u; mine = 0u;
#pragma unroll
        for (unsigned j = 0; j < 16; ++j) { const unsigned c = xb_ld(&bar[XB_XCNT(j)]); sum += c; cnt += (c > 0u) ? 1u : 0u; mine = (j == x) ? c : mine; }
        if (sum == G) break;
        __builtin_amdgcn_s_sleep(1);
        if ((++sp & 255u) == 0u) { if (xb_ld(&bar[XB_TMO])) break; if (sp > XB_SPIN_CAP) { atomicAdd(&bar[XB_TMO], 1u); break; } }
    }
    nloc = mine > 0u ? mine : 1u; nx = cnt > 0u ? cnt : 1u;
}

__device__ __forceinline__ void xcd_barrier(const XcdBarrier& b) {
    asm volatile("s_waitcnt vmcnt(0)" ::: "memory");
    __syncthreads();
    if (threadIdx.x == 0) {
        unsigned* bar = b.bar;
        __builtin_amdgcn_s_waitcnt(0);
        unsigned nloc = b.st[0], nx = b.st[1];
        if (nloc == 0u) { xcd_barrier_complete(bar, b.x, nloc, nx); b.st[0] = nloc; b.st[1] = nx; }
        const unsigned old = xb_add(&bar[XB_XSUB(b.x)], 1u);
        const unsigned gen = old / nloc;
        if (old + 1u == (gen + 1u) * nloc) {
            __builtin_amdgcn_fence(__ATOMIC_RELEASE, "agent");
            asm volatile("s_waitcnt vmcnt(0)" ::: "memory");
            const unsigned og = xb_add(&bar[XB_TOP], 1u);
            const unsigned tg = og / nx;
            if (og + 1u == (tg + 1u) * nx) xb_add(&bar[XB_TOPGEN], 1u);
            else XB_SPIN(xb_ld(&bar[XB_TOPGEN]) == tg, bar);
            __builtin_amdgcn_fence(__ATOMIC_ACQUIRE, "agent");
            xb_add(&bar[XB_XGEN(b.x)], 1u);
            asm volatile("s_waitcnt vmcnt(0)" ::: "memory");
        } else {
            XB_SPIN(xb_ld(&bar[XB_XGEN(b.x)]) == gen, bar);
            __builtin_amdgcn_fence(__ATOMIC_ACQUIRE, "agent");
            asm volatile("s_waitcnt vmcnt(0)" ::: "memory");
        }
    }
    __syncthreads();
}

constexpr int LDS_BYTES = ScanLds<256>::TOTAL > pg8::STAGE_BYTES ? ScanLds<256>::TOTAL : pg8::STAGE_BYTES;
static_assert(LDS_BYTES <= 163840, "LDS");
static_assert(LDS_BYTES >= (256 + 128) * LDT * 2 && LDS_BYTES >= 3 * 64 * (KLD + VLD) * 2 && LDS_BYTES >= (5120 + 8 * 5 * 64) * 4, "LDS phases");

DI void ffn_and_ln(const Params& p, const XcdBarrier& xb, char* lds, int layer, const bf16_t* w13, const bf16_t* w2) {
  const float* mods = (const float*)(p.ws + OFF_MODS); float* hctx = (float*)(p.ws + OFF_HCTX); bf16_t* a = (bf16_t*)(p.ws + OFF_A); bf16_t* U = (bf16_t*)(p.ws + F_U);
  { EpiSwiglu e{U}; big_gemm(a, w13, T_ALL, 5632, 1024, e, lds); }
  xcd_barrier(xb);
  { EpiResid e{p.out, hctx, p.out, hctx, mods + (size_t)layer * 5 * 6144 + 5 * 1024}; big_gemm(U, w2, T_ALL, 1024, FF, e, lds); }
  xcd_barrier(xb);
  ln_phase(p, layer, 1, layer < 3 ? layer + 1 : 3, 0, layer < 3);
  xcd_barrier(xb);
}

__global__ void __launch_bounds__(NTHR) mega(Params p) {
  __shared__ __attribute__((aligned(16))) char lds[LDS_BYTES];
  cg::grid_group grid = cg::this_grid();
  __shared__ uint4 xb_words;
  if (threadIdx.x == 0) xb_words = make_uint4(0u, 0u, 0u, 0u);
  __syncthreads();
  const XcdBarrier xb = xcd_barrier_post((unsigned*)(p.ws + OFF_BAR), (volatile LAS unsigned*)&xb_words);
  float* ldsf = (float*)lds;
  const float* mods = (const float*)(p.ws + OFF_MODS); float* hctx = (float*)(p.ws + OFF_HCTX); bf16_t* a = (bf16_t*)(p.ws + OFF_A);
  const float2* tabR = (const float2*)(p.ws + OFF_TABR); const float2* tabM = (const float2*)(p.ws + OFF_TABM); float* rs = (float*)(p.ws + OFF_RS);
  ada_phase(p, ldsf);
  tables_phase(p);
  convert_w<2>(p.ret_w_in, 6144, 1024, (bf16_t*)(p.ws + W0_RETIN), 6144, nullptr, ldsf);
  convert_w<0>(p.ret_w_out, 1024, 2048, (bf16_t*)(p.ws + W0_RETOUT), 1024, nullptr, ldsf);
  convert_w<1>(p.w13, 5632, 1024, (bf16_t*)(p.ws + W0_W13), 5632, nullptr, ldsf);
  convert_w<0>(p.w2, 1024, FF, (bf16_t*)(p.ws + W0_W2), 1024, nullptr, ldsf);
  grid.sync();
  modulate_phase(p, p.x, p.ctx, 0);
  xcd_barrier(xb);
  { const bf16_t* wi = (const bf16_t*)(p.ws + W0_RETIN);
    { EpiRetQK e{(bf16_t*)(p.ws + R_QK), tabR}; big_gemm(a, wi, T_ALL, 2048, 1024, e, lds); }
    { EpiStore e{(bf16_t*)(p.ws + R_V), (bf16_t*)(p.ws + R_V), 1 << 30, 2048, 2048, 1.f}; big_gemm(a, wi + (size_t)2048 * 1024, T_ALL, 2048, 1024, e, lds); }
    xcd_barrier(xb);
    scan_phase<256, false>(p, lds);
    xcd_barrier(xb);
    { EpiStore e{(bf16_t*)(p.ws + R_QK), (bf16_t*)(p.ws + R_QK), 1 << 30, 2048, 2048, 1.f}; big_gemm(a, wi + (size_t)4096 * 1024, T_ALL, 2048, 1024, e, lds); }
    xcd_barrier(xb);
    ret_readout_phase(p);
    xcd_barrier(xb);
    { EpiResid e{p.x, p.ctx, p.out, hctx, mods + 2 * 1024}; big_gemm((const bf16_t*)(p.ws + R_O), (const bf16_t*)(p.ws + W0_RETOUT), T_ALL, 1024, 2048, e, lds); }
    xcd_barrier(xb);
    ln_phase(p, 0, 0, 0, 3, true);
    convert_w<0>(p.na_w_qkv, 3072, 1024, (bf16_t*)(p.ws + W1_QKV), 3072, nullptr, ldsf);
    convert_w<0>(p.na_w_out, 1024, 1024, (bf16_t*)(p.ws + W1_OUT), 1024, nullptr, ldsf);
    convert_w<1>(p.w13 + (size_t)1 * 1024 * 5632, 5632, 1024, (bf16_t*)(p.ws + W1_W13), 5632, nullptr, ldsf);
    convert_w<0>(p.w2 + (size_t)1 * FF * 1024, 1024, FF, (bf16_t*)(p.ws + W1_W2), 1024, nullptr, ldsf);
    convert_w<5>(p.mla_w_down, 800, 1024, (bf16_t*)(p.ws + W2_DOWN), 1024, nullptr, ldsf);
    convert_w<3>(p.mla_w_uq, 1536, 512, (bf16_t*)(p.ws + W2_UQ), 1536, p.mla_q_norm, ldsf);
    convert_w<4>(p.mla_w_ukv, 2048, 256, (bf16_t*)(p.ws + W2_UKV), 2048, p.mla_kv_norm, ldsf);
    convert_w<0>(p.mla_w_out, 1024, 1024, (bf16_t*)(p.ws + W2_OUT), 1024, nullptr, ldsf);
    convert_w<1>(p.w13 + (size_t)2 * 1024 * 5632, 5632, 1024, (bf16_t*)(p.ws + W2_W13), 5632, nullptr, ldsf);
    convert_w<0>(p.w2 + (size_t)2 * FF * 1024, 1024, FF, (bf16_t*)(p.ws + W2_W2), 1024, nullptr, ldsf);
    convert_w<0>(p.hg_w_in, 5120, 1024, (bf16_t*)(p.ws + W3_IN), 5120, nullptr, ldsf);
    convert_w<0>(p.hg_w_out, 1024, 1024, (bf16_t*)(p.ws + W3_OUT), 1024, nullptr, ldsf);
    convert_w<1>(p.w13 + (size_t)3 * 1024 * 5632, 5632, 1024, (bf16_t*)(p.ws + W3_W13), 5632, nullptr, ldsf);
    convert_w<0>(p.w2 + (size_t)3 * FF * 1024, 1024, FF, (bf16_t*)(p.ws + W3_W2), 1024, nullptr, ldsf);
    xcd_barrier(xb);
    ffn_and_ln(p, xb, lds, 0, (const bf16_t*)(p.ws + W0_W13), (const bf16_t*)(p.ws + W0_W2));
  }
  { const bf16_t* wq = (const bf16_t*)(p.ws + W1_QKV);
    { EpiStore e{(bf16_t*)(p.ws + N_Q), (bf16_t*)(p.ws + N_K), 1024, 1024, 1024, 0.125f}; big_gemm(a, wq, T_ALL, 2048, 1024, e, lds); }
    { GemmArgs g{a, 1024, wq + (size_t)2048 * 1024, 1024, T_ALL, 1024, 1024}; EpiVT e{(bf16_t*)(p.ws + N_VT), nullptr}; gemm_phase<true>(g, e, lds); }
    xcd_barrier(xb);
    na_attn_phase(p, lds);
    xcd_barrier(xb);
    { EpiResid e{p.out, hctx, p.out, hctx, mods + (size_t)1 * 5 * 6144 + 2 * 1024}; big_gemm(a, (const bf16_t*)(p.ws + W1_OUT), T_ALL, 1024, 1024, e, lds); }
    xcd_barrier(xb);
    ln_phase(p, 1, 0, 1, 3, true);
    xcd_barrier(xb);
    ffn_and_ln(p, xb, lds, 1, (const bf16_t*)(p.ws + W1_W13), (const bf16_t*)(p.ws + W1_W2));
  }
  { const bf16_t* d0 = (const bf16_t*)(p.ws + M_D0);
    { EpiStore e{(bf16_t*)(p.ws + M_D0), (bf16_t*)(p.ws + M_D0), 1 << 30, 1024, 1024, 1.f}; big_gemm(a, (const bf16_t*)(p.ws + W2_DOWN), T_ALL, 1024, 1024, e, lds); }
    xcd_barrier(xb);
    mla_stats_phase(p);
    xcd_barrier(xb);
    { GemmArgs g{d0, 1024, (const bf16_t*)(p.ws + W2_UQ), 512, T_ALL, 1536, 512}; EpiMlaQ e{(bf16_t*)(p.ws + M_Q), rs, tabM}; gemm_phase<false>(g, e, lds); }
    { GemmArgs g{d0 + 512, 1024, (const bf16_t*)(p.ws + W2_UKV), 256, T_ALL, 1024, 256}; EpiMlaK e{(bf16_t*)(p.ws + M_K), rs}; gemm_phase<false>(g, e, lds); }
    { GemmArgs g{d0 + 512, 1024, (const bf16_t*)(p.ws + W2_UKV) + (size_t)1024 * 256, 256, T_ALL, 1024, 256}; EpiVT e{(bf16_t*)(p.ws + M_VT), rs}; gemm_phase<true>(g, e, lds); }
    xcd_barrier(xb);
    mla_attn_phase(p, lds);
    xcd_barrier(xb);
    { EpiResid e{p.out, hctx, p.out, hctx, mods + (size_t)2 * 5 * 6144 + 2 * 1024}; big_gemm(a, (const bf16_t*)(p.ws + W2_OUT), T_ALL, 1024, 1024, e, lds); }
    xcd_barrier(xb);
    ln_phase(p, 2, 0, 2, 3, true);
    xcd_barrier(xb);
    ffn_and_ln(p, xb, lds, 2, (const bf16_t*)(p.ws + W2_W13), (const bf16_t*)(p.ws + W2_W2));
  }
  { { EpiHg e{(bf16_t*)(p.ws + H_P)}; big_gemm(a, (const bf16_t*)(p.ws + W3_IN), T_ALL, 5120, 1024, e, lds); }
    xcd_barrier(xb);
    scan_phase<128, true>(p, lds);
    xcd_barrier(xb);
    hg_readout_phase(p);
    xcd_barrier(xb);
    { EpiResid e{p.out, hctx, p.out, hctx, mods + (size_t)3 * 5 * 6144 + 2 * 1024}; big_gemm(a, (const bf16_t*)(p.ws + W3_OUT), T_ALL, 1024, 1024, e, lds); }
    xcd_barrier(xb);
    ln_phase(p, 3, 0, 3, 3, true);
    xcd_barrier(xb);
    ffn_and_ln(p, xb, lds, 3, (const bf16_t*)(p.ws + W3_W13), (const bf16_t*)(p.ws + W3_W2));
  }
}

extern "C" void kernel_launch(void* const* d_in, const int* in_sizes, int n_in, void* d_out, int out_size, void* d_ws, size_t ws_size, hipStream_t stream) {
  static int grid_blocks = 0;
  if (!grid_blocks) {
    int dev = 0, cus = 0, per_cu = 0;
    (void)hipGetDevice(&dev);
    (void)hipDeviceGetAttribute(&cus, hipDeviceAttributeMultiprocessorCount, dev);
    (void)hipOccupancyMaxActiveBlocksPerMultiprocessor(&per_cu, mega, NTHR, 0);
    if (per_cu != 1) per_cu = 1;
    grid_blocks = cus * per_cu;
  }
  if (ws_size < WS_NEED) { fprintf(stderr, "workspace too small: %zu\n", ws_size); return; }
  Params p{};
  const float** f = (const float**)&p;
  for (int i = 0; i < 26; ++i) f[i] = (const float*)d_in[i];
  p.out = (float*)d_out; p.ws = (char*)d_ws;
  (void)hipMemsetAsync((char*)d_ws + OFF_BAR, 0, XCD_BAR_WORDS * 4, stream);
  void* args[] = {&p};
  hipError_t e = hipLaunchCooperativeKernel((void*)mega, dim3(grid_blocks), dim3(NTHR), args, 0, stream);
  if (e != hipSuccess) fprintf(stderr, "cooperative launch failed: %s (grid %d)\n", hipGetErrorString(e), grid_blocks);
}
```

Before: 10.10 ms.

## Defer LayerNorm application into residual epilogues, cache NA context K/V in LDS, rework HGRN prep

LayerNorm phases no longer write the normalized fp32 residual back. They store only per-token mean and rstd, and the following residual GEMM epilogue applies the normalization when it reads the residual. This removes one full fp32 write pass per LN. Neighbourhood attention now works per (batch, head, quarter), staging the 256 context keys and values plus that head's bias table in LDS so context tiles are read from LDS instead of global memory. The HGRN2 scan prep now processes feature pairs over 8 segments and uses cumulative products with rcp in place of log/exp, which risks underflow or precision loss in long gate products.

```diff
diff --git a/kernel.hip b/kernel.hip
--- a/kernel.hip
+++ b/kernel.hip
@@ -41,6 +41,7 @@
 constexpr size_t OFF_WR = OFF_BIG;
 constexpr size_t OFF_S = 180 * MiB;
 constexpr size_t WS_NEED = 512 * MiB;
+constexpr size_t OFF_LNS = 510 * MiB;
 constexpr size_t W0_RETIN = OFF_W0, W0_RETOUT = W0_RETIN + (size_t)6144 * 1024 * 2, W0_W13 = W0_RETOUT + (size_t)1024 * 2048 * 2, W0_W2 = W0_W13 + (size_t)5632 * 1024 * 2;
 constexpr size_t SZ_W13 = (size_t)5632 * 1024 * 2, SZ_W2 = (size_t)1024 * 2816 * 2, SZ_SQ = (size_t)1024 * 1024 * 2;
 constexpr size_t W1_QKV = OFF_WR, W1_OUT = W1_QKV + (size_t)3072 * 1024 * 2, W1_W13 = W1_OUT + SZ_SQ, W1_W2 = W1_W13 + SZ_W13;
@@ -149,8 +150,8 @@
     *(u32x4*)(a + (size_t)t * 1024 + c0) = o;
   }
 }
-DI void ln_phase(const Params& p, int lnlayer, int lnidx, int ml, int js, bool write_a) {
-  const float* mods = (const float*)(p.ws + OFF_MODS); bf16_t* a = (bf16_t*)(p.ws + OFF_A); float* hctx = (float*)(p.ws + OFF_HCTX);
+DI void ln_phase(const Params& p, int lnlayer, int lnidx, int ml, int js, bool final_out) {
+  const float* mods = (const float*)(p.ws + OFF_MODS); bf16_t* a = (bf16_t*)(p.ws + OFF_A); float* hctx = (float*)(p.ws + OFF_HCTX); float2* lns = (float2*)(p.ws + OFF_LNS);
   const int tid = threadIdx.x, lane = tid & 63, gw = blockIdx.x * 8 + (tid >> 6), nw = gridDim.x * 8;
   const float* gp = p.ln_g + (size_t)(lnlayer * 2 + lnidx) * 1024; const float* bp = p.ln_b + (size_t)(lnlayer * 2 + lnidx) * 1024;
   for (int t = gw; t < T_ALL; t += nw) {
@@ -166,12 +167,13 @@
 #pragma unroll
     for (int o = 1; o < 64; o <<= 1) q += __shfl_xor(q, o);
     const float rstd = rsqrtf(q * (1.f / 1024.f) + 1e-5f);
+    if (!final_out && lane == 0) lns[t] = make_float2(mean, rstd);
     const float* m = mods + (size_t)(ml * 5 + modvec(t)) * 6144 + (size_t)js * 1024;
 #pragma unroll
     for (int i = 0; i < 4; ++i) { const int c0 = i * 256 + lane * 4;
       const f32x4 y = v[i] * rstd * *(const f32x4*)(gp + c0) + *(const f32x4*)(bp + c0);
-      *(f32x4*)(hr + c0) = y;
-      if (write_a) { const f32x4 z = y * (1.f + *(const f32x4*)(m + 1024 + c0)) + *(const f32x4*)(m + c0); u32x2 o; o.x = pk2(z[0], z[1]); o.y = pk2(z[2], z[3]); *(u32x2*)(a + (size_t)t * 1024 + c0) = o; } }
+      if (final_out) *(f32x4*)(hr + c0) = y;
+      else { const f32x4 z = y * (1.f + *(const f32x4*)(m + 1024 + c0)) + *(const f32x4*)(m + c0); u32x2 o; o.x = pk2(z[0], z[1]); o.y = pk2(z[2], z[3]); *(u32x2*)(a + (size_t)t * 1024 + c0) = o; } }
   }
 }
 
@@ -408,7 +410,9 @@
     if (rs) { v[0] *= rs[2 * m + 1]; v[1] *= rs[2 * m + 3]; v[2] *= rs[2 * m + 5]; v[3] *= rs[2 * m + 7]; }
     st4bf(vt + ((size_t)(b * 1024 + n)) * PB + pos, v); } };
 struct EpiResid { static constexpr bool PAIR = false; const float* slat; const float* sctx; float* dlat; float* dctx; const float* gate;
-  DI void operator()(int m, int n, f32x4 v) const { const int mv = modvec(m); const f32x4 hv = *(const f32x4*)(hrowc(slat, sctx, m) + n); const f32x4 gt = *(const f32x4*)(gate + (size_t)mv * 6144 + n);
+  const float2* lns; const float* lg; const float* lb;
+  DI void operator()(int m, int n, f32x4 v) const { const int mv = modvec(m); f32x4 hv = *(const f32x4*)(hrowc(slat, sctx, m) + n); const f32x4 gt = *(const f32x4*)(gate + (size_t)mv * 6144 + n);
+    if (lns) { const float2 st = lns[m]; hv = (hv - st.x) * st.y * *(const f32x4*)(lg + n) + *(const f32x4*)(lb + n); }
     *(f32x4*)(hrow(dlat, dctx, m) + n) = ALPHA * hv + gt * v; } };
 struct EpiSwiglu { static constexpr bool PAIR = true; bf16_t* u;
   DI void pair(int m, int f, f32x4 gt, f32x4 up) const { f32x4 r; r[0] = siluf(gt[0]) * up[0]; r[1] = siluf(gt[1]) * up[1]; r[2] = siluf(gt[2]) * up[2]; r[3] = siluf(gt[3]) * up[3]; st4bf(u + (size_t)m * FF + f, r); } };
@@ -532,8 +536,10 @@
   }
 }
 
+constexpr int NKC = 72, NVC = 264;
 template <bool CTX>
-DI void na_wave(const bf16_t* __restrict__ Q, const bf16_t* __restrict__ K, const bf16_t* __restrict__ vT, bf16_t* __restrict__ o, const float* rpb  , int b, int h, int r, int n, int lane) {
+DI void na_wave(const bf16_t* __restrict__ Q, const bf16_t* __restrict__ K, const bf16_t* __restrict__ vT, bf16_t* __restrict__ o, const float* rpb  ,
+                const bf16_t* Kc, const bf16_t* Vc  , int b, int h, int r, int n, int lane) {
   constexpr int NT = CTX ? 16 : 32;
   const int g = lane >> 4, l16 = lane & 15; const size_t tokbase = (size_t)b * PB;
   const int qpos = CTX ? (n * 16 + l16) : (LC + r * 64 + n * 16 + l16);
@@ -543,16 +549,22 @@
   f32x4 S[NT];
 #pragma unroll
   for (int kt = 0; kt < NT; ++kt) {
-    int kpos;
-    if (!CTX && kt < 16) kpos = LC + (rs + (kt >> 1)) * 64 + band0 + 16 * (kt & 1) + l16; else kpos = 16 * (CTX ? kt : kt - 16) + l16;
-    const bf16_t* kp = K + (tokbase + kpos) * 1024 + h * 64 + g * 8;
-    f32x4 s = mfma16(*(const bf16x8*)kp, q0, (f32x4){0.f, 0.f, 0.f, 0.f}); s = mfma16(*(const bf16x8*)(kp + 32), q1, s);
-    if (!CTX && kt < 16) { const int qcol = 16 * n + l16, wstart = clampi(qcol - 8, 0, 48); const float* bp = rpb + (rs + (kt >> 1) - r + 7) * 31;
+    f32x4 s;
+    if (!CTX && kt < 16) {
+      const int kpos = LC + (rs + (kt >> 1)) * 64 + band0 + 16 * (kt & 1) + l16;
+      const bf16_t* kp = K + (tokbase + kpos) * 1024 + h * 64 + g * 8;
+      s = mfma16(*(const bf16x8*)kp, q0, (f32x4){0.f, 0.f, 0.f, 0.f}); s = mfma16(*(const bf16x8*)(kp + 32), q1, s);
+      const int qcol = 16 * n + l16, wstart = clampi(qcol - 8, 0, 48); const float* bp = rpb + (rs + (kt >> 1) - r + 7) * 31;
 #pragma unroll
       for (int rr = 0; rr < 4; ++rr) { const int kcol = band0 + 16 * (kt & 1) + 4 * g + rr; const bool ok = kcol >= wstart && kcol < wstart + 16;
-        s[rr] = ok ? (s[rr] + bp[clampi(kcol - qcol + 15, 0, 30)]) * LOG2E : -1e30f; } }
-    else s = s * LOG2E;
+        s[rr] = ok ? (s[rr] + bp[clampi(kcol - qcol + 15, 0, 30)]) * LOG2E : -1e30f; }
+    } else {
+      const bf16_t* kp = Kc + (16 * (CTX ? kt : kt - 16) + l16) * NKC + g * 8;
+      s = mfma16(*(const bf16x8*)kp, q0, (f32x4){0.f, 0.f, 0.f, 0.f}); s = mfma16(*(const bf16x8*)(kp + 32), q1, s);
+      s = s * LOG2E;
+    }
     S[kt] = s;
+    if ((kt & 3) == 3) asm volatile("" ::: "memory");
   }
   float mx = S[0][0];
 #pragma unroll
@@ -570,11 +582,17 @@
   const bf16_t* vb = vT + ((size_t)(b * 16 + h) * 64 + l16) * PB;
 #pragma unroll
   for (int kk = 0; kk < NT / 2; ++kk) {
-    int pos0;
-    if (!CTX && kk < 8) pos0 = LC + (rs + kk) * 64 + band0 + 4 * g; else pos0 = 32 * (CTX ? kk : kk - 8) + 4 * g;
     const bf16x8 pf = pack8(S[2 * kk][0], S[2 * kk][1], S[2 * kk][2], S[2 * kk][3], S[2 * kk + 1][0], S[2 * kk + 1][1], S[2 * kk + 1][2], S[2 * kk + 1][3]);
-#pragma unroll
-    for (int dt = 0; dt < 4; ++dt) { const bf16_t* vp = vb + (size_t)(dt * 16) * PB + pos0; const bf16x8 vf = cat44(*(const s16x4*)vp, *(const s16x4*)(vp + 16)); O[dt] = mfma16(vf, pf, O[dt]); }
+    if (!CTX && kk < 8) {
+      const int pos0 = LC + (rs + kk) * 64 + band0 + 4 * g;
+#pragma unroll
+      for (int dt = 0; dt < 4; ++dt) { const bf16_t* vp = vb + (size_t)(dt * 16) * PB + pos0; const bf16x8 vf = cat44(*(const s16x4*)vp, *(const s16x4*)(vp + 16)); O[dt] = mfma16(vf, pf, O[dt]); }
+    } else {
+      const int pos0 = 32 * (CTX ? kk : kk - 8) + 4 * g;
+#pragma unroll
+      for (int dt = 0; dt < 4; ++dt) { const bf16_t* vp = Vc + (dt * 16 + l16) * NVC + pos0; const bf16x8 vf = cat44(*(const s16x4*)vp, *(const s16x4*)(vp + 16)); O[dt] = mfma16(vf, pf, O[dt]); }
+    }
+    if ((kk & 1) == 1) asm volatile("" ::: "memory");
   }
   const float inv = 1.f / ls; bf16_t* op = o + (tokbase + qpos) * 1024 + h * 64 + 4 * g;
 #pragma unroll
@@ -582,18 +600,25 @@
 }
 DI void na_attn_phase(const Params& p, char* lds) {
   const bf16_t* Q = (const bf16_t*)(p.ws + N_Q); const bf16_t* K = (const bf16_t*)(p.ws + N_K); const bf16_t* vT = (const bf16_t*)(p.ws + N_VT); bf16_t* o = (bf16_t*)(p.ws + OFF_A);
-  float* rl = (float*)lds; const int tid = threadIdx.x, lane = tid & 63, w = tid >> 6;
-  __syncthreads();
-  for (int e = tid; e < 16 * 465; e += NTHR) rl[e] = p.na_rpb[e];
-  __syncthreads();
-  for (int item = blockIdx.x; item < 4096 + 128; item += gridDim.x) {
-    if (item < 4096) { const int hhf = item & 1, n = (item >> 1) & 3, r = (item >> 3) & 127, b = item >> 10; const int h = hhf * 8 + w; na_wave<false>(Q, K, vT, o, rl + h * 465, b, h, r, n, lane); }
-    else { const int it = item - 4096; const int hhf = it & 1, qb = (it >> 1) & 15, b = it >> 5; const int h = hhf * 8 + w; na_wave<true>(Q, K, vT, o, rl + h * 465, b, h, 0, qb, lane); }
+  bf16_t* Kc = (bf16_t*)lds; bf16_t* Vc = Kc + 256 * NKC; float* rl = (float*)(Vc + 64 * NVC);
+  const int tid = threadIdx.x, lane = tid & 63, w = tid >> 6;
+  for (int item = blockIdx.x; item < 256; item += gridDim.x) {
+    const int qtr = item & 3, h = (item >> 2) & 15, b = item >> 6; const size_t tokbase = (size_t)b * PB;
+    __syncthreads();
+#pragma unroll
+    for (int i = 0; i < 4; ++i) { const int e = tid + NTHR * i; const int key = e >> 3, kc = e & 7; *(u32x4*)(Kc + key * NKC + kc * 8) = *(const u32x4*)(K + (tokbase + key) * 1024 + h * 64 + kc * 8); }
+#pragma unroll
+    for (int i = 0; i < 4; ++i) { const int e = tid + NTHR * i; const int d = e >> 5, pc = e & 31; *(u32x4*)(Vc + d * NVC + pc * 8) = *(const u32x4*)(vT + ((size_t)(b * 16 + h) * 64 + d) * PB + pc * 8); }
+    for (int e = tid; e < 465; e += NTHR) rl[e] = p.na_rpb[h * 465 + e];
+    __syncthreads();
+#pragma unroll 1
+    for (int j = 0; j < 16; ++j) { const int qi = j * 8 + w; int ln = lane; asm volatile("" : "+v"(ln)); na_wave<false>(Q, K, vT, o, rl, Kc, Vc, b, h, qtr * 32 + (qi >> 2), qi & 3, ln); }
+    if (w < 4) na_wave<true>(Q, K, vT, o, rl, Kc, Vc, b, h, 0, qtr * 4 + w, lane);
   }
 }
 
 template <int DK> struct ScanLds { static constexpr int QLD = DK + 8, TLD = 72;
-  static constexpr int OFF_QD = 0, OFF_KD = OFF_QD + 64 * QLD * 2, OFF_VT = OFF_KD + 64 * QLD * 2, OFF_ATT = OFF_VT + 64 * TLD * 2, OFF_ST = OFF_ATT + 64 * TLD * 2, OFF_EB = OFF_ST + 64 * QLD * 2, OFF_QS = OFF_EB + DK * 4, TOTAL = OFF_QS + 4 * DK * 4; };
+  static constexpr int OFF_QD = 0, OFF_KD = OFF_QD + 64 * QLD * 2, OFF_VT = OFF_KD + 64 * QLD * 2, OFF_ATT = OFF_VT + 64 * TLD * 2, OFF_ST = OFF_ATT + 64 * TLD * 2, OFF_EB = OFF_ST + 64 * QLD * 2, OFF_QS = OFF_EB + DK * 4, TOTAL = OFF_QS + 8 * DK * 4; };
 DI int scan_pos(int dir, int i, int tl) { if (dir == 0) return i * 64 + tl; return i < 4 ? 255 - (i * 64 + tl) : 8447 - ((i - 4) * 64 + tl); }
 DI bf16x8 gather8(const bf16_t* p, int stride) {
   const unsigned a0 = p[0], a1 = p[stride], a2 = p[2 * stride], a3 = p[3 * stride], a4 = p[4 * stride], a5 = p[5 * stride], a6 = p[6 * stride], a7 = p[7 * stride];
@@ -619,39 +644,43 @@
       if (dir == 0) { octx = (bf16_t*)(p.ws + R_O) + tokbase * 2048 + h * 512 + sl * 64; olat = octx + (size_t)LC * 2048; }
       else { octx = (bf16_t*)(p.ws + OFF_HCTX) + (size_t)b * LC * 2048 + h * 512 + sl * 64; olat = (bf16_t*)p.out + (size_t)b * LL * 2048 + h * 512 + sl * 64; } }
     float lg = 0.f; if (!HG) lg = -__expf(p.ret_decay[dir * 4 + h]);
-    float lb = 0.f; if (HG) lb = lbv[h * 128 + (tid & 127)];
+    float lb0 = 0.f, lb1 = 0.f; if (HG) { lb0 = lbv[h * 128 + 2 * (tid & 63)]; lb1 = lbv[h * 128 + 2 * (tid & 63) + 1]; }
     f32x4 sacc[KT][4];
 #pragma unroll
     for (int a = 0; a < KT; ++a)
 #pragma unroll
       for (int v = 0; v < 4; ++v) sacc[a][v] = (f32x4){0.f, 0.f, 0.f, 0.f};
-    u32x4 rq[4], rk[4], rvv; unsigned short rf[16], rqq[16]; float bl[16], qv[16], kv[16];
+    u32x4 rq[4], rk[4], rvv; unsigned rf[8], rqq[8]; float bl[16], qv[16], kv[16];
     const int vtl = tid & 63, vvc = tid >> 6;
     auto issue = [&](int i) {
-      if (HG) { const int k = tid & 127, qt = tid >> 7;
-#pragma unroll
-        for (int j = 0; j < 16; ++j) { const size_t row = tokbase + scan_pos(dir, i, qt * 16 + j); rf[j] = ksrc[row * ldq + k]; rqq[j] = qsrc[row * ldq + k]; } }
+      if (HG) { const int kp = tid & 63, seg = tid >> 6;
+#pragma unroll
+        for (int j = 0; j < 8; ++j) { const size_t row = tokbase + scan_pos(dir, i, seg * 8 + j); rf[j] = *(const unsigned*)(ksrc + row * ldq + 2 * kp); rqq[j] = *(const unsigned*)(qsrc + row * ldq + 2 * kp); } }
       else {
 #pragma unroll
         for (int it = 0; it < 4; ++it) { const int e = tid + NTHR * it, tl = e >> 5, kc = e & 31; const size_t row = tokbase + scan_pos(dir, i, tl); rq[it] = *(const u32x4*)(qsrc + row * ldq + kc * 8); rk[it] = *(const u32x4*)(ksrc + row * ldq + kc * 8); } }
       { const size_t row = tokbase + scan_pos(dir, i, vtl); rvv = *(const u32x4*)(vsrc + row * ldv + vvc * 8); }
     };
     auto prep = [&]() {
-      const int k = tid & 127, qt = tid >> 7; float run = 0.f;
-#pragma unroll
-      for (int j = 0; j < 16; ++j) { const float f = bf2f(rf[j]); qv[j] = bf2f(rqq[j]); const float sg = 1.f / (1.f + __expf(-f)); const float fg = lb + (1.f - lb) * sg; kv[j] = 1.f - fg; run += __logf(fg); bl[j] = run; }
-      qs[qt * DK + k] = run;
+      const int kp = tid & 63, seg = tid >> 6; float run0 = 1.f, run1 = 1.f;
+#pragma unroll
+      for (int j = 0; j < 8; ++j) { const float f0 = bflo(rf[j]), f1 = bfhi(rf[j]); qv[2 * j] = bflo(rqq[j]); qv[2 * j + 1] = bfhi(rqq[j]);
+        const float s0 = __builtin_amdgcn_rcpf(1.f + __expf(-f0)), s1 = __builtin_amdgcn_rcpf(1.f + __expf(-f1)); const float g0 = lb0 + (1.f - lb0) * s0, g1 = lb1 + (1.f - lb1) * s1;
+        kv[2 * j] = 1.f - g0; kv[2 * j + 1] = 1.f - g1; run0 *= g0; run1 *= g1; bl[2 * j] = run0; bl[2 * j + 1] = run1; }
+      qs[seg * DK + 2 * kp] = run0; qs[seg * DK + 2 * kp + 1] = run1;
     };
     __syncthreads();
     issue(0); if (HG) prep();
     __syncthreads();
     for (int i = 0; i < 132; ++i) {
-      if (HG) { const int k = tid & 127, qt = tid >> 7; float off = 0.f;
-#pragma unroll
-        for (int q = 0; q < 3; ++q) if (q < qt) off += qs[q * DK + k];
-        if (qt == 3) eb[k] = __expf(off + bl[15]);
-#pragma unroll
-        for (int j = 0; j < 16; ++j) { const int tl = qt * 16 + j; const float bb = bl[j] + off; Qd[tl * QLD + k] = f2bf(qv[j] * __expf(bb)); Kd[tl * QLD + k] = f2bf(kv[j] * __expf(-bb)); } }
+      if (HG) { const int kp = tid & 63, seg = tid >> 6; float off0 = 1.f, off1 = 1.f;
+#pragma unroll
+        for (int q = 0; q < 7; ++q) if (q < seg) { off0 *= qs[q * DK + 2 * kp]; off1 *= qs[q * DK + 2 * kp + 1]; }
+        if (seg == 7) { eb[2 * kp] = off0 * bl[14]; eb[2 * kp + 1] = off1 * bl[15]; }
+#pragma unroll
+        for (int j = 0; j < 8; ++j) { const int tl = seg * 8 + j; const float p0 = bl[2 * j] * off0, p1 = bl[2 * j + 1] * off1;
+          *(unsigned*)(Qd + tl * QLD + 2 * kp) = pk2(qv[2 * j] * p0, qv[2 * j + 1] * p1);
+          *(unsigned*)(Kd + tl * QLD + 2 * kp) = pk2(kv[2 * j] * __builtin_amdgcn_rcpf(p0), kv[2 * j + 1] * __builtin_amdgcn_rcpf(p1)); } }
       else {
         if (tid < DK) eb[tid] = __expf(64.f * lg);
 #pragma unroll
@@ -819,9 +848,9 @@
   const float* mods = (const float*)(p.ws + OFF_MODS); float* hctx = (float*)(p.ws + OFF_HCTX); bf16_t* a = (bf16_t*)(p.ws + OFF_A); bf16_t* U = (bf16_t*)(p.ws + F_U);
   { EpiSwiglu e{U}; big_gemm(a, w13, T_ALL, 5632, 1024, e, lds); }
   xcd_barrier(xb);
-  { EpiResid e{p.out, hctx, p.out, hctx, mods + (size_t)layer * 5 * 6144 + 5 * 1024}; big_gemm(U, w2, T_ALL, 1024, FF, e, lds); }
+  { EpiResid e{p.out, hctx, p.out, hctx, mods + (size_t)layer * 5 * 6144 + 5 * 1024, (const float2*)(p.ws + OFF_LNS), p.ln_g + (size_t)(layer * 2) * 1024, p.ln_b + (size_t)(layer * 2) * 1024}; big_gemm(U, w2, T_ALL, 1024, FF, e, lds); }
   xcd_barrier(xb);
-  ln_phase(p, layer, 1, layer < 3 ? layer + 1 : 3, 0, layer < 3);
+  ln_phase(p, layer, 1, layer < 3 ? layer + 1 : 3, 0, layer == 3);
   xcd_barrier(xb);
 }
 
@@ -854,9 +883,9 @@
     xcd_barrier(xb);
     ret_readout_phase(p);
     xcd_barrier(xb);
-    { EpiResid e{p.x, p.ctx, p.out, hctx, mods + 2 * 1024}; big_gemm((const bf16_t*)(p.ws + R_O), (const bf16_t*)(p.ws + W0_RETOUT), T_ALL, 1024, 2048, e, lds); }
-    xcd_barrier(xb);
-    ln_phase(p, 0, 0, 0, 3, true);
+    { EpiResid e{p.x, p.ctx, p.out, hctx, mods + 2 * 1024, nullptr, nullptr, nullptr}; big_gemm((const bf16_t*)(p.ws + R_O), (const bf16_t*)(p.ws + W0_RETOUT), T_ALL, 1024, 2048, e, lds); }
+    xcd_barrier(xb);
+    ln_phase(p, 0, 0, 0, 3, false);
     convert_w<0>(p.na_w_qkv, 3072, 1024, (bf16_t*)(p.ws + W1_QKV), 3072, nullptr, ldsf);
     convert_w<0>(p.na_w_out, 1024, 1024, (bf16_t*)(p.ws + W1_OUT), 1024, nullptr, ldsf);
     convert_w<1>(p.w13 + (size_t)1 * 1024 * 5632, 5632, 1024, (bf16_t*)(p.ws + W1_W13), 5632, nullptr, ldsf);
@@ -880,9 +909,9 @@
     xcd_barrier(xb);
     na_attn_phase(p, lds);
     xcd_barrier(xb);
-    { EpiResid e{p.out, hctx, p.out, hctx, mods + (size_t)1 * 5 * 6144 + 2 * 1024}; big_gemm(a, (const bf16_t*)(p.ws + W1_OUT), T_ALL, 1024, 1024, e, lds); }
-    xcd_barrier(xb);
-    ln_phase(p, 1, 0, 1, 3, true);
+    { EpiResid e{p.out, hctx, p.out, hctx, mods + (size_t)1 * 5 * 6144 + 2 * 1024, (const float2*)(p.ws + OFF_LNS), p.ln_g + (size_t)(0 * 2 + 1) * 1024, p.ln_b + (size_t)(0 * 2 + 1) * 1024}; big_gemm(a, (const bf16_t*)(p.ws + W1_OUT), T_ALL, 1024, 1024, e, lds); }
+    xcd_barrier(xb);
+    ln_phase(p, 1, 0, 1, 3, false);
     xcd_barrier(xb);
     ffn_and_ln(p, xb, lds, 1, (const bf16_t*)(p.ws + W1_W13), (const bf16_t*)(p.ws + W1_W2));
   }
@@ -897,9 +926,9 @@
     xcd_barrier(xb);
     mla_attn_phase(p, lds);
     xcd_barrier(xb);
-    { EpiResid e{p.out, hctx, p.out, hctx, mods + (size_t)2 * 5 * 6144 + 2 * 1024}; big_gemm(a, (const bf16_t*)(p.ws + W2_OUT), T_ALL, 1024, 1024, e, lds); }
-    xcd_barrier(xb);
-    ln_phase(p, 2, 0, 2, 3, true);
+    { EpiResid e{p.out, hctx, p.out, hctx, mods + (size_t)2 * 5 * 6144 + 2 * 1024, (const float2*)(p.ws + OFF_LNS), p.ln_g + (size_t)(1 * 2 + 1) * 1024, p.ln_b + (size_t)(1 * 2 + 1) * 1024}; big_gemm(a, (const bf16_t*)(p.ws + W2_OUT), T_ALL, 1024, 1024, e, lds); }
+    xcd_barrier(xb);
+    ln_phase(p, 2, 0, 2, 3, false);
     xcd_barrier(xb);
     ffn_and_ln(p, xb, lds, 2, (const bf16_t*)(p.ws + W2_W13), (const bf16_t*)(p.ws + W2_W2));
   }
@@ -909,9 +938,9 @@
     xcd_barrier(xb);
     hg_readout_phase(p);
     xcd_barrier(xb);
-    { EpiResid e{p.out, hctx, p.out, hctx, mods + (size_t)3 * 5 * 6144 + 2 * 1024}; big_gemm(a, (const bf16_t*)(p.ws + W3_OUT), T_ALL, 1024, 1024, e, lds); }
-    xcd_barrier(xb);
-    ln_phase(p, 3, 0, 3, 3, true);
+    { EpiResid e{p.out, hctx, p.out, hctx, mods + (size_t)3 * 5 * 6144 + 2 * 1024, (const float2*)(p.ws + OFF_LNS), p.ln_g + (size_t)(2 * 2 + 1) * 1024, p.ln_b + (size_t)(2 * 2 + 1) * 1024}; big_gemm(a, (const bf16_t*)(p.ws + W3_OUT), T_ALL, 1024, 1024, e, lds); }
+    xcd_barrier(xb);
+    ln_phase(p, 3, 0, 3, 3, false);
     xcd_barrier(xb);
     ffn_and_ln(p, xb, lds, 3, (const bf16_t*)(p.ws + W3_W13), (const bf16_t*)(p.ws + W3_W2));
   }
```

Result: faster. 9.408 ms (-6.9%).
